# Optimization experiments

Hardware: AMD Instinct MI355X
Metric: run time of the kernel (lower is better)

The kernel has to match this reference:

```python
"""Hybrid parallel-head-group layer for a chunk-causal streaming encoder.

Each layer: RMSNorm -> one combined input projection whose output columns are
partitioned between a forgetting-attention (FoX) head group and an mLSTM head group.
Each group also has its own SiLU gate path. After the mixers run, a per-head RMSNorm
is applied to each group, each group is multiplied by its gate, the groups are
concatenated, and one output projection feeds a residual add. A final RMSNorm follows
the trunk.

Inputs:  x (BATCH, SEQ, D_MODEL) float32, per-layer parameters stacked on a leading DEPTH axis.
Output:  (BATCH, SEQ, D_MODEL)
"""
import jax
import jax.numpy as jnp
from jax import lax
import numpy as np

D_MODEL = 2048
BATCH = 4
SEQ = 4096
DEPTH = 1

CHUNK = 64
Q_BLOCK = 128
NORM_EPS = 1e-6
NEG_INF = -1e30

FOX_HEADS = 8
FOX_HEAD_DIM = D_MODEL // (2 * FOX_HEADS)
FOX_WIDTH = FOX_HEADS * FOX_HEAD_DIM

MLSTM_HEADS = 8
MLSTM_V_DIM = D_MODEL // (2 * MLSTM_HEADS)
MLSTM_QK_DIM = MLSTM_V_DIM // 2
MLSTM_V_WIDTH = MLSTM_HEADS * MLSTM_V_DIM
MLSTM_QK_WIDTH = MLSTM_HEADS * MLSTM_QK_DIM
CONV_WIDTH = 4

MIX_WIDTH = FOX_WIDTH + MLSTM_V_WIDTH

IN_SIZES = (FOX_WIDTH, FOX_WIDTH, FOX_WIDTH, FOX_WIDTH, FOX_HEADS,
            MLSTM_QK_WIDTH, MLSTM_QK_WIDTH, MLSTM_V_WIDTH, MLSTM_V_WIDTH, MLSTM_V_WIDTH,
            MLSTM_HEADS, MLSTM_HEADS)
IN_COLS = sum(IN_SIZES)


def rms_norm(x, g):
    xf = x.astype(jnp.float32)
    y = xf * lax.rsqrt(jnp.mean(xf * xf, axis=-1, keepdims=True) + NORM_EPS)
    return (y * g.astype(jnp.float32)).astype(x.dtype)


def head_rms_norm(y, g):
    h, d = y.shape[1], y.shape[3]
    yf = y.astype(jnp.float32)
    yf = yf * lax.rsqrt(jnp.mean(yf * yf, axis=-1, keepdims=True) + NORM_EPS)
    return (yf * g.reshape(h, d)[None, :, None, :].astype(jnp.float32)).astype(y.dtype)


def to_heads(t, n_heads):
    b, s, w = t.shape
    return t.reshape(b, s, n_heads, w // n_heads).transpose(0, 2, 1, 3)


def from_heads(t):
    b, h, s, d = t.shape
    return t.transpose(0, 2, 1, 3).reshape(b, s, h * d)


def causal_dwconv(u, w, bias):
    s = u.shape[1]
    up = jnp.pad(u, ((0, 0), (CONV_WIDTH - 1, 0), (0, 0)))
    y = up[:, 0:s] * w[0]
    for j in range(1, CONV_WIDTH):
        y = y + up[:, j:j + s] * w[j]
    return y + bias


def fox_attention(q, k, v, f_pre):
    '''Forgetting attention. q, k, v: (B, H, S, d); f_pre: (B, H, S) float32 forget logits.
    logit[t, s] = q_t.k_s / sqrt(d) + sum_{s<j<=t} log sigmoid(f_pre[j]), for s <= t.'''
    b, h, s, d = q.shape
    cum_logf = jnp.cumsum(jax.nn.log_sigmoid(f_pre), axis=-1)
    scale = d ** -0.5
    kpos = jnp.arange(s)

    def block(i):
        start = i * Q_BLOCK
        qb = lax.dynamic_slice_in_dim(q, start, Q_BLOCK, axis=2)
        fq = lax.dynamic_slice_in_dim(cum_logf, start, Q_BLOCK, axis=2)
        logits = jnp.einsum('bhqd,bhkd->bhqk', qb, k).astype(jnp.float32) * scale
        logits = logits + fq[..., :, None] - cum_logf[..., None, :]
        qpos = start + jnp.arange(Q_BLOCK)
        mask = kpos[None, :] <= qpos[:, None]
        p = jax.nn.softmax(jnp.where(mask, logits, NEG_INF), axis=-1)
        return jnp.einsum('bhqk,bhkd->bhqd', p.astype(v.dtype), v)

    out = lax.map(block, jnp.arange(s // Q_BLOCK))
    return out.transpose(1, 2, 0, 3, 4).reshape(b, h, s, d)


def mlstm_chunkwise(q, k, v, i_pre, log_f):
    '''Stabilised mLSTM in chunkwise-parallel form (all float32).
    q, k: (B, H, S, dk) with k pre-scaled by dk^-0.5; v: (B, H, S, dv);
    i_pre: (B, H, S) exponential input gate logits; log_f: (B, H, S) log sigmoid forget gate.
    State per head: C (dv, dk), n (dk), running-max stabiliser m.'''
    b, h, s, dk = q.shape
    dv = v.shape[-1]
    nc = s // CHUNK

    def chunks(t):
        return jnp.moveaxis(t.reshape(b, h, nc, CHUNK, *t.shape[3:]), 2, 0)

    causal = jnp.tril(jnp.ones((CHUNK, CHUNK), dtype=bool))

    def body(carry, inp):
        c_prev, n_prev, m_prev = carry
        qc, kc, vc, ic, fc = inp
        bcum = jnp.cumsum(fc, axis=-1)
        dmat = bcum[..., :, None] - bcum[..., None, :] + ic[..., None, :]
        dmat = jnp.where(causal, dmat, NEG_INF)
        inter = bcum + m_prev[..., None]
        m_t = jnp.maximum(inter, jnp.max(dmat, axis=-1))
        w_intra = jnp.exp(dmat - m_t[..., None])
        w_inter = jnp.exp(inter - m_t)
        sc = jnp.einsum('bhtd,bhsd->bhts', qc, kc) * w_intra
        num = (jnp.einsum('bhts,bhsv->bhtv', sc, vc)
               + w_inter[..., None] * jnp.einsum('bhtd,bhvd->bhtv', qc, c_prev))
        den = jnp.sum(sc, axis=-1) + w_inter * jnp.einsum('bhtd,bhd->bht', qc, n_prev)
        h_t = num / jnp.maximum(jnp.abs(den), jnp.exp(-m_t))[..., None]
        b_last = bcum[..., -1]
        w_s = b_last[..., None] - bcum + ic
        m_new = jnp.maximum(b_last + m_prev, jnp.max(w_s, axis=-1))
        decay = jnp.exp(b_last + m_prev - m_new)
        w_s = jnp.exp(w_s - m_new[..., None])
        c_new = decay[..., None, None] * c_prev + jnp.einsum('bhs,bhsv,bhsd->bhvd', w_s, vc, kc)
        n_new = decay[..., None] * n_prev + jnp.einsum('bhs,bhsd->bhd', w_s, kc)
        return (c_new, n_new, m_new), h_t

    init = (jnp.zeros((b, h, dv, dk), jnp.float32),
            jnp.zeros((b, h, dk), jnp.float32),
            jnp.zeros((b, h), jnp.float32))
    _, hs = lax.scan(body, init, (chunks(q), chunks(k), chunks(v), chunks(i_pre), chunks(log_f)))
    return jnp.moveaxis(hs, 0, 2).reshape(b, h, s, dv)


def setup_inputs(seed: int = 0) -> dict:
    key = jax.random.key(seed)
    ks = jax.random.split(key, 13)
    f32 = jnp.float32
    nrm = jax.random.normal
    x = nrm(ks[0], (BATCH, SEQ, D_MODEL), f32)
    norm_w = 1.0 + 0.02 * nrm(ks[1], (DEPTH, D_MODEL), f32)
    w_in = nrm(ks[2], (DEPTH, D_MODEL, IN_COLS), f32) * D_MODEL ** -0.5
    fox_f_bias = jnp.linspace(2.0, 5.0, FOX_HEADS, dtype=f32)[None, :] + 0.1 * nrm(ks[3], (DEPTH, FOX_HEADS), f32)
    conv_w = nrm(ks[4], (DEPTH, CONV_WIDTH, 2 * MLSTM_QK_WIDTH), f32) * CONV_WIDTH ** -0.5
    conv_b = 0.01 * nrm(ks[5], (DEPTH, 2 * MLSTM_QK_WIDTH), f32)
    mlstm_i_bias = -3.0 + 0.1 * nrm(ks[6], (DEPTH, MLSTM_HEADS), f32)
    mlstm_f_bias = jnp.linspace(3.0, 6.0, MLSTM_HEADS, dtype=f32)[None, :] + 0.1 * nrm(ks[7], (DEPTH, MLSTM_HEADS), f32)
    fox_out_norm_w = 1.0 + 0.02 * nrm(ks[8], (DEPTH, FOX_WIDTH), f32)
    mlstm_out_norm_w = 1.0 + 0.02 * nrm(ks[9], (DEPTH, MLSTM_V_WIDTH), f32)
    w_out = nrm(ks[10], (DEPTH, MIX_WIDTH, D_MODEL), f32) * MIX_WIDTH ** -0.5
    final_norm_w = 1.0 + 0.02 * nrm(ks[11], (D_MODEL,), f32)
    return {'x': x, 'norm_w': norm_w, 'w_in': w_in, 'fox_f_bias': fox_f_bias,
            'conv_w': conv_w, 'conv_b': conv_b, 'mlstm_i_bias': mlstm_i_bias,
            'mlstm_f_bias': mlstm_f_bias, 'fox_out_norm_w': fox_out_norm_w,
            'mlstm_out_norm_w': mlstm_out_norm_w, 'w_out': w_out, 'final_norm_w': final_norm_w}


def reference(x, norm_w, w_in, fox_f_bias, conv_w, conv_b, mlstm_i_bias, mlstm_f_bias,
              fox_out_norm_w, mlstm_out_norm_w, w_out, final_norm_w):
    f32 = jnp.float32
    split_idx = [int(v) for v in np.cumsum(IN_SIZES)[:-1]]
    for l in range(DEPTH):
        h = rms_norm(x, norm_w[l])
        proj = jnp.einsum('bsd,de->bse', h, w_in[l])
        (fq, fk, fv, fz, ff, mq, mk, mv, mo, mz, mi, mf) = jnp.split(proj, split_idx, axis=-1)

        f_pre = (ff + fox_f_bias[l]).astype(f32).transpose(0, 2, 1)
        ya = fox_attention(to_heads(fq, FOX_HEADS), to_heads(fk, FOX_HEADS),
                           to_heads(fv, FOX_HEADS), f_pre)
        ya = from_heads(head_rms_norm(ya, fox_out_norm_w[l])) * jax.nn.silu(fz)

        qk = jax.nn.silu(causal_dwconv(jnp.concatenate([mq, mk], axis=-1), conv_w[l], conv_b[l]))
        q_m = to_heads(qk[..., :MLSTM_QK_WIDTH], MLSTM_HEADS).astype(f32)
        k_m = to_heads(qk[..., MLSTM_QK_WIDTH:], MLSTM_HEADS).astype(f32) * MLSTM_QK_DIM ** -0.5
        v_m = to_heads(mv, MLSTM_HEADS).astype(f32)
        i_pre = (mi + mlstm_i_bias[l]).astype(f32).transpose(0, 2, 1)
        log_f = jax.nn.log_sigmoid((mf + mlstm_f_bias[l]).astype(f32)).transpose(0, 2, 1)
        hb = mlstm_chunkwise(q_m, k_m, v_m, i_pre, log_f)
        hb = (hb * jax.nn.sigmoid(to_heads(mo, MLSTM_HEADS).astype(f32))).astype(x.dtype)
        yb = from_heads(head_rms_norm(hb, mlstm_out_norm_w[l])) * jax.nn.silu(mz)

        y = jnp.concatenate([ya, yb], axis=-1)
        x = x + jnp.einsum('bse,ed->bsd', y, w_out[l])
    return rms_norm(x, final_norm_w)
```

## Files before the change

kernel.hip:

```cpp
#include <hip/hip_runtime.h>
#include <hip/hip_cooperative_groups.h>
#include <cstdio>
#include <cstdint>
namespace cg = cooperative_groups;

constexpr int BATCH = 4, SEQ = 4096, DM = 2048, M_TOK = BATCH * SEQ;
constexpr int NH = 8, HD = 128, DK = 64, CHUNK = 64, NCHUNK = SEQ / CHUNK;
constexpr int IN_COLS = 8216, NMAIN = 8192, NGATE = 32;
constexpr float NORM_EPS = 1e-6f;
constexpr float LOG2E = 1.4426950408889634f;
constexpr float QSCALE = 0.08838834764831845f * 1.4426950408889634f;

constexpr size_t MiB = 1u << 20;
constexpr size_t WS_CTL = 0;
constexpr size_t WS_KNRM = 1 * MiB, WS_KSUF = 1 * MiB + 8192, WS_KBND = 1 * MiB + 16384;
constexpr size_t WS_GATE = 2 * MiB;
constexpr size_t WS_ROWSS = 4 * MiB;
constexpr size_t WS_WGT = 6 * MiB;
constexpr size_t WS_KBIAS = 7 * MiB;
constexpr size_t WS_MST = 9 * MiB;
constexpr size_t WS_NLOC = 10 * MiB;
constexpr size_t WS_NPREV = 11 * MiB;
constexpr size_t WS_GV = 12 * MiB;
constexpr size_t WS_WOUT = 16 * MiB;
constexpr size_t WS_WIN = 32 * MiB;
constexpr size_t WS_QC = 32 * MiB;
constexpr size_t WS_KC = 48 * MiB;
constexpr size_t WS_XN = 64 * MiB;
constexpr size_t WS_Y = 64 * MiB;
constexpr size_t WS_SEC = 128 * MiB;
constexpr size_t SEC_BYTES = 32 * MiB;
constexpr size_t WS_KLOC = 384 * MiB;
constexpr size_t WS_DELTA = 384 * MiB;
constexpr size_t WS_CPREV = 448 * MiB;
constexpr size_t WS_END = 480 * MiB;
enum { SEC_FQ = 0, SEC_FK, SEC_FV, SEC_FZ, SEC_MQK, SEC_MV, SEC_MO, SEC_MZ };

typedef unsigned short bf16;
typedef unsigned v4u __attribute__((ext_vector_type(4)));
typedef unsigned v2u __attribute__((ext_vector_type(2)));
typedef float f32x16 __attribute__((ext_vector_type(16)));
#define LAS __attribute__((address_space(3)))
#define LDS_WAIT() asm volatile("s_waitcnt lgkmcnt(0)" ::: "memory")

__device__ __forceinline__ unsigned f2bf(float f) { unsigned u = __builtin_bit_cast(unsigned, f); return (u + 0x7fffu + ((u >> 16) & 1u)) >> 16; }
typedef float f32x2_t __attribute__((ext_vector_type(2))); typedef __bf16 bf16x2_t __attribute__((ext_vector_type(2)));
__device__ __forceinline__ unsigned pk2(float lo, float hi) { f32x2_t v = {lo, hi}; bf16x2_t b = __builtin_convertvector(v, bf16x2_t); return __builtin_bit_cast(unsigned, b); }
__device__ __forceinline__ float bf2f(unsigned h) { return __builtin_bit_cast(float, (h & 0xffffu) << 16); }
__device__ __forceinline__ float bflo(unsigned w) { return __builtin_bit_cast(float, w << 16); }
__device__ __forceinline__ float bfhi(unsigned w) { return __builtin_bit_cast(float, w & 0xffff0000u); }
__device__ __forceinline__ float wave_sum(float v) {
#pragma unroll
    for (int o = 1; o < 64; o <<= 1) v += __shfl_xor(v, o);
    return v;
}
__device__ __forceinline__ float wave_max(float v) {
#pragma unroll
    for (int o = 1; o < 64; o <<= 1) v = fmaxf(v, __shfl_xor(v, o));
    return v;
}
#define DPP_F(x, old, ctrl, rm, bm) __builtin_bit_cast(float, __builtin_amdgcn_update_dpp(__builtin_bit_cast(int, (float)(old)), __builtin_bit_cast(int, (float)(x)), ctrl, rm, bm, false))
__device__ __forceinline__ float wave_scan_add(float v) {
    float s = v + DPP_F(v, 0.f, 0x111, 0xf, 0xf); s += DPP_F(v, 0.f, 0x112, 0xf, 0xf); s += DPP_F(v, 0.f, 0x113, 0xf, 0xf);
    s += DPP_F(s, 0.f, 0x114, 0xf, 0xe); s += DPP_F(s, 0.f, 0x118, 0xf, 0xc);
    s += DPP_F(s, 0.f, 0x142, 0xa, 0xf); s += DPP_F(s, 0.f, 0x143, 0xc, 0xf);
    return s;
}
__device__ __forceinline__ float wave_scan_max(float v) {
    const float NI = -__builtin_inff();
    float s = fmaxf(v, DPP_F(v, NI, 0x111, 0xf, 0xf)); s = fmaxf(s, DPP_F(v, NI, 0x112, 0xf, 0xf)); s = fmaxf(s, DPP_F(v, NI, 0x113, 0xf, 0xf));
    s = fmaxf(s, DPP_F(s, NI, 0x114, 0xf, 0xe)); s = fmaxf(s, DPP_F(s, NI, 0x118, 0xf, 0xc));
    s = fmaxf(s, DPP_F(s, NI, 0x142, 0xa, 0xf)); s = fmaxf(s, DPP_F(s, NI, 0x143, 0xc, 0xf));
    return s;
}
__device__ __forceinline__ float logsigmoidf(float x) { return fminf(x, 0.f) - log1pf(expf(-fabsf(x))); }
__device__ __forceinline__ float siluf(float x) { return x / (1.f + expf(-x)); }
__device__ __forceinline__ float sigmoidf_(float x) { return 1.f / (1.f + expf(-x)); }

namespace pg8 {
#define PG8_LAS __attribute__((address_space(3)))
typedef unsigned short bf16_t;
typedef short bf16x8 __attribute__((ext_vector_type(8)));
typedef float f32x4 __attribute__((ext_vector_type(4)));
typedef unsigned u32x4 __attribute__((ext_vector_type(4)));
constexpr int BM = 256, BK = 64, HALF = 128, HTB = HALF * BK * 2  , STAGE_BYTES = 8 * HTB, NXCD = 8, WGM = 4;

__host__ __device__ __forceinline__ int lds_byte(int r, int c) { const int st = (r >> 4) * 2 + (c >> 5), rr = r & 15, cc = c & 31, ob = rr * 64 + cc * 2; return st * 1024 + (ob ^ (((ob >> 9) & 1) << 5)); }
__host__ __device__ __forceinline__ void stage_rc(int b, int& R, int& C) { const int st = b / 1024, sb = b % 1024, swz = sb ^ (((sb >> 9) & 1) << 5); R = (st >> 1) * 16 + swz / 64; C = (st & 1) * 32 + (swz % 64) / 2; }
__host__ __device__ __forceinline__ int perm32(int rho) { const int n = rho >> 4, i = rho & 15; return 8 * (i >> 2) + 4 * n + (i & 3); }

struct Unit { int pm, pn; };
struct Gemm { const bf16_t* A; const bf16_t* Bt; int M, N, K; };

struct StaticOrder {
    int nM, nN, nwg, G, c;
    __host__ __device__ void init(int M, int N, int G_, int c_) { nM = M / BM; nN = N / BM; nwg = nM * nN; G = G_; c = c_; }
    __host__ __device__ bool next(int i, Unit& u) const {
        const long L = (long)i * G + c; if (L >= nwg) return false;
        int wgid = (int)L; { const int q = nwg / NXCD, r = nwg % NXCD, xcd = wgid % NXCD, off = wgid / NXCD; wgid = (xcd < r ? xcd * (q + 1) : r * (q + 1) + (xcd - r) * q) + off; }
        const int nig = WGM * nN, gid = wgid / nig, fm = gid * WGM, gsz = (nM - fm) < WGM ? (nM - fm) : WGM;
        u.pm = fm + ((wgid % nig) % gsz); u.pn = (wgid % nig) / gsz; return true;
    }
    __device__ __forceinline__ void a_ready(const Unit&) const {}
    __device__ __forceinline__ void done(const Unit&) const {}
};

__device__ __forceinline__ unsigned cvt_pk_bf16(float lo, float hi) { return pk2(lo, hi); }

struct XcdColOrder {
    int nM, nN, G, c;
    __host__ __device__ void init(int M, int N, int G_, int c_) { nM = M / BM; nN = N / BM; G = G_; c = c_; }
    __host__ __device__ bool next(int i, Unit& u) const {
        const int x = c & 7, j = c >> 3, per = nN >> 3, rows = (G >> 3) / per;
        u.pn = x * per + j / rows; u.pm = i * rows + j % rows; return u.pm < nM;
    }
    __device__ __forceinline__ void a_ready(const Unit&) const {}
    __device__ __forceinline__ void done(const Unit&) const {}
};

struct EpiProj {
    static constexpr bool PERM = true, AFTER_DRAIN = false;
    unsigned char* secbase; float qscale;
    __device__ __forceinline__ void operator()(const f32x4 (&acc)[2][2][4][2], const Unit& u, int wr, int wc, int fr, int fq) const {
        const int sec = u.pn >> 2, t4 = u.pn & 3;
        const int row0 = u.pm * BM + wr * 64 + fr;
        bf16_t* base = (bf16_t*)(secbase + (size_t)sec * (32u << 20));
        const float sc = sec == 0 ? qscale : 1.f;
        size_t rstride, bjstride, off0;
        if (sec < 3) {
            const int b = row0 >> 12, s0 = row0 & 4095;
            rstride = 128; bjstride = (size_t)4096 * 128; off0 = ((size_t)(b * 8 + t4 * 2) * 4096 + s0) * 128 + wc * 32 + 8 * fq;
        } else {
            rstride = 1024; bjstride = 128; off0 = (size_t)row0 * 1024 + t4 * 256 + wc * 32 + 8 * fq;
        }
#pragma unroll
        for (int ai = 0; ai < 2; ++ai)
#pragma unroll
            for (int m = 0; m < 4; ++m) { bf16_t* rowp = base + off0 + (size_t)(ai * HALF + m * 16) * rstride;
#pragma unroll
                for (int bj = 0; bj < 2; ++bj) { f32x4 v0 = acc[ai][bj][m][0] * sc, v1 = acc[ai][bj][m][1] * sc;
                    u32x4 w; w.x = cvt_pk_bf16(v0[0], v0[1]); w.y = cvt_pk_bf16(v0[2], v0[3]); w.z = cvt_pk_bf16(v1[0], v1[1]); w.w = cvt_pk_bf16(v1[2], v1[3]);
                    __builtin_nontemporal_store(w, (u32x4*)(rowp + bj * bjstride)); } }
    }
};
struct EpiOut {
    static constexpr bool PERM = true, AFTER_DRAIN = false;
    bf16_t* delta;
    __device__ __forceinline__ void operator()(const f32x4 (&acc)[2][2][4][2], const Unit& u, int wr, int wc, int fr, int fq) const {
        const int row0 = u.pm * BM + wr * 64 + fr; bf16_t* base = delta + (size_t)row0 * 2048 + u.pn * BM + wc * 32 + 8 * fq;
#pragma unroll
        for (int ai = 0; ai < 2; ++ai)
#pragma unroll
            for (int m = 0; m < 4; ++m) { bf16_t* rowp = base + (size_t)(ai * HALF + m * 16) * 2048;
#pragma unroll
                for (int bj = 0; bj < 2; ++bj) { const f32x4 v0 = acc[ai][bj][m][0], v1 = acc[ai][bj][m][1];
                    u32x4 w; w.x = cvt_pk_bf16(v0[0], v0[1]); w.y = cvt_pk_bf16(v0[2], v0[3]); w.z = cvt_pk_bf16(v1[0], v1[1]); w.w = cvt_pk_bf16(v1[2], v1[3]);
                    *(u32x4*)(rowp + bj * HALF) = w; } }
    }
};

template <class Epi, class Sched, bool ALIGN_EPI = false, bool SP2 = false>
__device__ __forceinline__ void gemm_phase(PG8_LAS unsigned char* lds, const Gemm g, const Sched& S, const Epi& E) {
    const int tid = threadIdx.x, wid = __builtin_amdgcn_readfirstlane(tid >> 6), lane = tid & 63, wr = wid >> 2, wc = wid & 3, fr = lane & 15, fq = lane >> 4;
    const int K = g.K, nt = K / BK;
    unsigned voffA[2], voffB[2];
#pragma unroll
    for (int i = 0; i < 2; ++i) { int R, C; stage_rc(tid * 16 + i * 8192, R, C); const int Rb = Epi::PERM ? ((R & ~31) + perm32(R & 31)) : R;
        voffA[i] = (unsigned)(R * K + C) * 2u; voffB[i] = (unsigned)(Rb * K + C) * 2u; }
    const size_t kstep = (size_t)(BK * 2);
    const size_t hstep = (size_t)HALF * K * 2;
    const size_t tstep = 2 * hstep;
    const unsigned ldsw = (unsigned)wid * 1024u;
    const int aoff = lds_byte(wr * 64 + fr, fq * 8), boff = lds_byte(wc * 32 + fr, fq * 8);
#define PG8_SA(b, h) (((b) * 2 + (h)) * HTB)
#define PG8_SB(b, h) ((4 + (b) * 2 + (h)) * HTB)
#define PG8_STAGE(bufoff, gbase, voff) do { _Pragma("unroll") for (int _i = 0; _i < 2; ++_i) \
        __builtin_amdgcn_global_load_lds((const unsigned*)((const char*)(gbase) + (voff)[_i]), (PG8_LAS unsigned*)(lds + (bufoff) + ldsw + _i * 8192), 16, 0, 0); } while (0)
#define PG8_LDA(dst, b, h) do { _Pragma("unroll") for (int m = 0; m < 4; ++m) _Pragma("unroll") for (int k = 0; k < 2; ++k) dst[m][k] = *(const PG8_LAS bf16x8*)(lds + PG8_SA(b, h) + aoff + m * 2048 + k * 1024); } while (0)
#define PG8_LDB(dst, b, h) do { _Pragma("unroll") for (int n = 0; n < 2; ++n) _Pragma("unroll") for (int k = 0; k < 2; ++k) dst[n][k] = *(const PG8_LAS bf16x8*)(lds + PG8_SB(b, h) + boff + n * 2048 + k * 1024); } while (0)
#define PG8_MMA(ai, bj, At, Bt) do { __builtin_amdgcn_s_setprio(1); _Pragma("unroll") for (int m = 0; m < 4; ++m) _Pragma("unroll") for (int n = 0; n < 2; ++n) _Pragma("unroll") for (int k = 0; k < 2; ++k) \
        acc[ai][bj][m][n] = __builtin_amdgcn_mfma_f32_16x16x32_bf16(Bt[n][k], At[m][k], acc[ai][bj][m][n], 0, 0, 0); __builtin_amdgcn_s_setprio(0); } while (0)
#define PG8_WAIT_V(n) asm volatile("s_waitcnt vmcnt(" #n ")" ::: "memory")
#define PG8_WAIT_L(n) asm volatile("s_waitcnt lgkmcnt(" #n ")" ::: "memory")
#define PG8_BAR __builtin_amdgcn_s_barrier()
#define PG8_SCHED __builtin_amdgcn_sched_barrier(0)
    Unit cur, nxt; int ui = 0;
    if (!S.next(0, cur)) return;
    f32x4 acc[2][2][4][2];
#pragma unroll
    for (int a = 0; a < 2; ++a)
#pragma unroll
        for (int b = 0; b < 2; ++b)
#pragma unroll
            for (int m = 0; m < 4; ++m)
#pragma unroll
                for (int n = 0; n < 2; ++n) acc[a][b][m][n] = (f32x4){0.f, 0.f, 0.f, 0.f};
    bf16x8 At[4][2], B0[2][2], B1[2][2];
    const char* cA = (const char*)g.A + (size_t)cur.pm * tstep; const char* cB = (const char*)g.Bt + (size_t)cur.pn * tstep;
    S.a_ready(cur);
    if constexpr (SP2) {
        PG8_STAGE(PG8_SB(0, 0), cB, voffB); PG8_STAGE(PG8_SB(0, 1), cB + hstep, voffB); PG8_STAGE(PG8_SA(0, 0), cA, voffA); PG8_STAGE(PG8_SA(0, 1), cA + hstep, voffA);
        if (wr == 1) PG8_BAR;
        PG8_WAIT_V(2); PG8_BAR;
        PG8_STAGE(PG8_SB(1, 0), cB + kstep, voffB); PG8_STAGE(PG8_SA(1, 0), cA + kstep, voffA); PG8_STAGE(PG8_SB(1, 1), cB + hstep + kstep, voffB);
        PG8_WAIT_V(6); PG8_BAR;
    } else {
        PG8_STAGE(PG8_SB(0, 0), cB, voffB); PG8_STAGE(PG8_SA(0, 0), cA, voffA); PG8_STAGE(PG8_SB(0, 1), cB + hstep, voffB); PG8_STAGE(PG8_SA(0, 1), cA + hstep, voffA);
        if (wr == 1) PG8_BAR;
        PG8_WAIT_V(4); PG8_BAR;
        PG8_STAGE(PG8_SB(1, 0), cB + kstep, voffB); PG8_STAGE(PG8_SA(1, 0), cA + kstep, voffA); PG8_STAGE(PG8_SB(1, 1), cB + hstep + kstep, voffB);
        PG8_WAIT_V(6); PG8_BAR;
    }
    for (;;) {
        const bool has_next = S.next(ui + 1, nxt);
        const char* nA = has_next ? (const char*)g.A + (size_t)nxt.pm * tstep : cA; const char* nB = has_next ? (const char*)g.Bt + (size_t)nxt.pn * tstep : cB;
        for (int t = 0; t < nt; t += 2) {
            const bool last = (t == nt - 2);
            const char* a1 = cA + (size_t)(t + 1) * kstep;
            const char* a2 = last ? nA : cA + (size_t)(t + 2) * kstep; const char* b2 = last ? nB : cB + (size_t)(t + 2) * kstep;
            const char* a3 = a2 + kstep; const char* b3 = b2 + kstep;
            if (last && has_next) S.a_ready(nxt);
            if constexpr (SP2) {
            PG8_LDB(B0, 0, 0); PG8_LDB(B1, 0, 1); PG8_SCHED; PG8_LDA(At, 0, 0); PG8_STAGE(PG8_SA(1, 1), a1 + hstep, voffA);
            PG8_WAIT_V(8); PG8_WAIT_L(0); PG8_BAR; PG8_MMA(0, 0, At, B0); PG8_MMA(0, 1, At, B1); PG8_BAR; PG8_SCHED;
            PG8_LDA(At, 0, 1); PG8_STAGE(PG8_SB(0, 0), b2, voffB); PG8_STAGE(PG8_SB(0, 1), b2 + hstep, voffB); PG8_STAGE(PG8_SA(0, 0), a2, voffA);
            PG8_WAIT_V(8); PG8_WAIT_L(0); PG8_BAR; PG8_MMA(1, 0, At, B0); PG8_MMA(1, 1, At, B1); PG8_BAR; PG8_SCHED;
            PG8_LDB(B0, 1, 0); PG8_LDB(B1, 1, 1); PG8_SCHED; PG8_LDA(At, 1, 0); PG8_STAGE(PG8_SA(0, 1), a2 + hstep, voffA);
            PG8_WAIT_V(8); PG8_WAIT_L(0); PG8_BAR; PG8_MMA(0, 0, At, B0); PG8_MMA(0, 1, At, B1); PG8_BAR; PG8_SCHED;
            PG8_LDA(At, 1, 1); PG8_STAGE(PG8_SB(1, 0), b3, voffB); PG8_STAGE(PG8_SB(1, 1), b3 + hstep, voffB); PG8_STAGE(PG8_SA(1, 0), a3, voffA);
            PG8_WAIT_V(8); PG8_WAIT_L(0); PG8_BAR; PG8_MMA(1, 0, At, B0); PG8_MMA(1, 1, At, B1); PG8_BAR; PG8_SCHED;
            } else {
            PG8_LDB(B0, 0, 0); PG8_SCHED; PG8_LDA(At, 0, 0); PG8_STAGE(PG8_SA(1, 1), a1 + hstep, voffA);
            PG8_WAIT_L(8); PG8_BAR; PG8_WAIT_L(0); PG8_MMA(0, 0, At, B0); PG8_BAR; PG8_SCHED;
            PG8_LDB(B1, 0, 1); PG8_STAGE(PG8_SB(0, 0), b2, voffB);
            PG8_BAR; PG8_WAIT_L(0); PG8_MMA(0, 1, At, B1); PG8_BAR;
            PG8_LDA(At, 0, 1); PG8_STAGE(PG8_SA(0, 0), a2, voffA);
            PG8_BAR; PG8_WAIT_L(0); PG8_MMA(1, 0, At, B0); PG8_BAR; PG8_SCHED;
            PG8_STAGE(PG8_SB(0, 1), b2 + hstep, voffB);
            PG8_WAIT_V(6); PG8_BAR; PG8_MMA(1, 1, At, B1); PG8_BAR;
            PG8_LDB(B0, 1, 0); PG8_SCHED; PG8_LDA(At, 1, 0); PG8_STAGE(PG8_SA(0, 1), a2 + hstep, voffA);
            PG8_WAIT_L(8); PG8_BAR; PG8_WAIT_L(0); PG8_MMA(0, 0, At, B0); PG8_BAR; PG8_SCHED;
            PG8_LDB(B1, 1, 1); PG8_STAGE(PG8_SB(1, 0), b3, voffB);
            PG8_BAR; PG8_WAIT_L(0); PG8_MMA(0, 1, At, B1); PG8_BAR;
            PG8_LDA(At, 1, 1); PG8_STAGE(PG8_SA(1, 0), a3, voffA);
            PG8_BAR; PG8_WAIT_L(0); PG8_MMA(1, 0, At, B0); PG8_BAR; PG8_SCHED;
            PG8_STAGE(PG8_SB(1, 1), b3 + hstep, voffB);
            PG8_WAIT_V(6); PG8_BAR; PG8_MMA(1, 1, At, B1); PG8_BAR;
            }
        }
        if constexpr (ALIGN_EPI) { if (wr == 0) PG8_BAR; }
        if constexpr (!Epi::AFTER_DRAIN) { E(acc, cur, wr, wc, fr, fq); S.done(cur); }
        if (!has_next) break;
#pragma unroll
        for (int a = 0; a < 2; ++a)
#pragma unroll
            for (int b = 0; b < 2; ++b)
#pragma unroll
                for (int m = 0; m < 4; ++m)
#pragma unroll
                    for (int n = 0; n < 2; ++n) acc[a][b][m][n] = (f32x4){0.f, 0.f, 0.f, 0.f};
        cur = nxt; cA = nA; cB = nB; ++ui;
        if constexpr (ALIGN_EPI) { if (wr == 1) PG8_BAR; }
    }
    PG8_WAIT_V(0);
    if constexpr (!ALIGN_EPI) { if (wr == 0) PG8_BAR; }
    PG8_BAR;
    if constexpr (Epi::AFTER_DRAIN) { E.fused(acc, cur, wr, wc, fr, fq, lds, wid, lane); S.done(cur); }
#undef PG8_SA
#undef PG8_SB
#undef PG8_STAGE
#undef PG8_LDA
#undef PG8_LDB
#undef PG8_MMA
#undef PG8_WAIT_V
#undef PG8_WAIT_L
#undef PG8_BAR
#undef PG8_SCHED
}
}
struct Args { const float* in[12]; float* out; unsigned char* ws; int ph_lo, ph_hi, flags, pad; };
enum { IN_X = 0, IN_NORMW, IN_WIN, IN_FOXFB, IN_CONVW, IN_CONVB, IN_MIB, IN_MFB, IN_FOXNW, IN_MNW, IN_WOUT, IN_FINW };
constexpr int NWAVES = 8, NTHREADS = 512;
constexpr int LDS_BYTES = 147456;

__device__ __forceinline__ void p0_transpose_gate(const float* W, int ldw, int k0, bf16* WT, int K, LAS float* scr, int lane) {
    const int n_ = lane & 31; const int sc = n_ < 8 ? 4096 + n_ : n_ < 16 ? 8200 + (n_ - 8) : n_ < 24 ? 8208 + (n_ - 16) : -1;
#pragma unroll 8
    for (int i = 0; i < 32; ++i) { const int kk = 2 * i + (lane >> 5); scr[kk * 33 + (lane & 31)] = sc >= 0 ? W[(size_t)(k0 + kk) * ldw + sc] : 0.f; }
    LDS_WAIT(); asm volatile("" ::: "memory");
    const int c = lane & 7;
#pragma unroll
    for (int j = 0; j < 4; ++j) { const int n = (lane >> 3) + 8 * j; const LAS float* s = scr + (8 * c) * 33 + n;
        v4u o; o.x = pk2(s[0 * 33], s[1 * 33]); o.y = pk2(s[2 * 33], s[3 * 33]); o.z = pk2(s[4 * 33], s[5 * 33]); o.w = pk2(s[6 * 33], s[7 * 33]);
        *(v4u*)(WT + (size_t)n * K + k0 + 8 * c) = o; }
    LDS_WAIT(); asm volatile("" ::: "memory");
}
struct XRow { pg8::f32x4 v[8]; };
__device__ __forceinline__ void xrow_load(XRow& R, const float* x, int m, int lane) {
    const pg8::f32x4* xr = (const pg8::f32x4*)(x + (size_t)m * DM) + 2 * lane;
#pragma unroll
    for (int j = 0; j < 4; ++j) { R.v[2 * j] = xr[128 * j]; R.v[2 * j + 1] = xr[128 * j + 1]; }
}
__device__ __forceinline__ void xrow_store(const XRow& R, const pg8::f32x4 (&g)[8], bf16* XN, int m, int lane) {
    float s = 0.f;
#pragma unroll
    for (int j = 0; j < 8; ++j) s += (R.v[j][0] * R.v[j][0] + R.v[j][1] * R.v[j][1]) + (R.v[j][2] * R.v[j][2] + R.v[j][3] * R.v[j][3]);
    const float rstd = 1.0f / sqrtf(wave_sum(s) * (1.f / DM) + NORM_EPS);
    v4u* o = (v4u*)(XN + (size_t)m * DM) + lane;
#pragma unroll
    for (int j = 0; j < 4; ++j) { const pg8::f32x4 a0 = R.v[2 * j] * rstd * g[2 * j], a1 = R.v[2 * j + 1] * rstd * g[2 * j + 1];
        v4u w; w.x = pk2(a0[0], a0[1]); w.y = pk2(a0[2], a0[3]); w.z = pk2(a1[0], a1[1]); w.w = pk2(a1[2], a1[3]); o[64 * j] = w; }
}
struct TTile { const float* src; bf16* dst; int ldw; };
__device__ __forceinline__ void ttile_load(const TTile& t, pg8::f32x4 (&r)[8], int wave, int lane) {
#pragma unroll
    for (int i = 0; i < 8; ++i) r[i] = *(const pg8::f32x4*)(t.src + (size_t)(8 * i + wave) * t.ldw + 4 * lane);
}
__device__ __forceinline__ void phase_prep(const Args& a, LAS unsigned char* lds, int nblk, int blk) {
    const int tid = threadIdx.x, lane = tid & 63, wave = tid >> 6;
    const int gw = blk * NWAVES + wave, NGW = nblk * NWAVES;
    const float* win = a.in[IN_WIN]; const float* wout = a.in[IN_WOUT];
    bf16* WIN_T = (bf16*)(a.ws + WS_WIN); bf16* WG_T = (bf16*)(a.ws + WS_WGT); bf16* WOUT_T = (bf16*)(a.ws + WS_WOUT);
    constexpr int T_MAIN = 32 * 32, T_OUT = 32 * 8, NTILES = T_MAIN + T_OUT, TP = 260;
    LAS float* tile = (LAS float*)lds;
#define P0_DECODE(it_, T_) do { int r_ = (it_); if (r_ < T_MAIN) { const int kb = r_ >> 5, n0 = 256 * (r_ & 31); T_.src = win + (size_t)(64 * kb) * IN_COLS + (n0 < 4096 ? n0 : n0 + 8); T_.dst = WIN_T + (size_t)n0 * DM + 64 * kb; T_.ldw = IN_COLS; } \
        else { r_ -= T_MAIN; const int kb = r_ >> 3, n0 = 256 * (r_ & 7); T_.src = wout + (size_t)(64 * kb) * DM + n0; T_.dst = WOUT_T + (size_t)n0 * DM + 64 * kb; T_.ldw = DM; } } while (0)
    if (!(a.flags & 1)) {
        TTile T; pg8::f32x4 r[8];
        int it = blk; if (it < NTILES) { P0_DECODE(it, T); ttile_load(T, r, wave, lane); }
        for (; it < NTILES; it += nblk) {
#pragma unroll
            for (int i = 0; i < 8; ++i) { const int k = 8 * i + wave; *(LAS pg8::f32x4*)(tile + k * TP + ((4 * lane + 4 * i) & 255)) = r[i]; }
            const bf16* dummy = nullptr; (void)dummy;
            bf16* dst = T.dst;
            const int itn = it + nblk; { const int itc = itn < NTILES ? itn : it; P0_DECODE(itc, T); ttile_load(T, r, wave, lane); } __builtin_amdgcn_sched_barrier(0);
            __syncthreads();
            const int c = lane & 7;
#pragma unroll
            for (int j = 0; j < 4; ++j) { const int n = 32 * wave + 8 * j + (lane >> 3); const LAS float* s = tile + (8 * c) * TP + ((n + 4 * c) & 255);
                v4u o; o.x = pk2(s[0 * TP], s[1 * TP]); o.y = pk2(s[2 * TP], s[3 * TP]); o.z = pk2(s[4 * TP], s[5 * TP]); o.w = pk2(s[6 * TP], s[7 * TP]);
                *(v4u*)(dst + (size_t)n * DM + 8 * c) = o; }
            __syncthreads();
        }
        if (gw < 32) p0_transpose_gate(win, IN_COLS, 64 * gw, WG_T, DM, (LAS float*)(lds + wave * 16384), lane);
        __syncthreads();
    }
#undef P0_DECODE
    const float* x = a.in[IN_X]; bf16* XN = (bf16*)(a.ws + WS_XN);
    pg8::f32x4 g[8];
    { const pg8::f32x4* wr = (const pg8::f32x4*)a.in[IN_NORMW] + 2 * lane;
#pragma unroll
      for (int j = 0; j < 4; ++j) { g[2 * j] = wr[128 * j]; g[2 * j + 1] = wr[128 * j + 1]; } }
    XRow R0, R1, R2, R3;
    int m = (a.flags & 2) ? M_TOK : gw;
#define XLD(R_, m_) do { xrow_load(R_, x, (m_) < M_TOK ? (m_) : M_TOK - 1, lane); __builtin_amdgcn_sched_barrier(0); } while (0)
#define XST(R_, m_) do { if ((m_) < M_TOK) xrow_store(R_, g, XN, (m_), lane); __builtin_amdgcn_sched_barrier(0); } while (0)
    XLD(R0, m); XLD(R1, m + NGW); XLD(R2, m + 2 * NGW);
    for (; m < M_TOK; m += 4 * NGW) {
        XLD(R3, m + 3 * NGW); XST(R0, m);
        XLD(R0, m + 4 * NGW); XST(R1, m + NGW);
        XLD(R1, m + 5 * NGW); XST(R2, m + 2 * NGW);
        XLD(R2, m + 6 * NGW); XST(R3, m + 3 * NGW);
    }
#undef XLD
#undef XST
}

__device__ __forceinline__ void gate_unit(const Args& a, LAS unsigned char* lds, int c) {
    const int tid = threadIdx.x, lane = tid & 63, wave = tid >> 6, r32 = lane & 31, hi = lane >> 5;
    const bf16* XN = (const bf16*)(a.ws + WS_XN); const bf16* WG_T = (const bf16*)(a.ws + WS_WGT);
    f32x16 acc0 = {}, acc1 = {};
    const bf16* a0 = XN + (size_t)(64 * c + r32) * DM + 256 * wave + 8 * hi; const bf16* a1 = a0 + (size_t)32 * DM;
    const bf16* bp = WG_T + (size_t)r32 * DM + 256 * wave + 8 * hi;
#pragma unroll 8
    for (int ks = 0; ks < 16; ++ks) {
        const pg8::bf16x8 A0 = *(const pg8::bf16x8*)(a0 + 16 * ks), A1 = *(const pg8::bf16x8*)(a1 + 16 * ks), Bf = *(const pg8::bf16x8*)(bp + 16 * ks);
        acc0 = __builtin_amdgcn_mfma_f32_32x32x16_bf16(A0, Bf, acc0, 0, 0, 0);
        acc1 = __builtin_amdgcn_mfma_f32_32x32x16_bf16(A1, Bf, acc1, 0, 0, 0);
    }
    LAS float* part = (LAS float*)lds;
#pragma unroll
    for (int r = 0; r < 16; ++r) { const int row = (r & 3) + 8 * (r >> 2) + 4 * hi;
        part[(wave * 64 + row) * 32 + r32] = acc0[r]; part[(wave * 64 + 32 + row) * 32 + r32] = acc1[r]; }
    __syncthreads();
    float* G = (float*)(a.ws + WS_GATE);
    for (int e = tid; e < 64 * 32; e += NTHREADS) { const int row = e >> 5, j = e & 31; float s = 0.f;
#pragma unroll
        for (int w = 0; w < 8; ++w) s += part[(w * 64 + row) * 32 + j];
        float v;
        if (j < 8) v = logsigmoidf(s + a.in[IN_FOXFB][j]); else if (j < 16) v = s + a.in[IN_MIB][j - 8]; else if (j < 24) v = logsigmoidf(s + a.in[IN_MFB][j - 16]); else v = 0.f;
        G[(size_t)(64 * c + row) * 32 + j] = v; }
    __syncthreads();
}

__device__ __forceinline__ void fox_cumsum_item(const Args& a, LAS unsigned char* lds, int it) {
    const int tid = threadIdx.x, lane = tid & 63, wave = tid >> 6; const int bh = it >> 3, part = it & 7, b = bh >> 3, h = bh & 7;
    const float* G = (const float*)(a.ws + WS_GATE) + (size_t)b * SEQ * 32 + h; bf16* KB = (bf16*)(a.ws + WS_KBIAS);
    LAS float* wtot = (LAS float*)lds;
    const int s = part * 512 + tid;
    const float v = G[(size_t)s * 32];
    float pre = 0.f;
    for (int j = 0; j < part; ++j) pre += G[(size_t)(j * 512 + tid) * 32];
    const float incl = wave_scan_add(v);
    pre = wave_sum(pre);
    if (lane == 63) wtot[wave] = incl;
    if (lane == 0) wtot[8 + wave] = pre;
    __syncthreads();
    float base = 0.f;
#pragma unroll
    for (int w = 0; w < 8; ++w) { base += wtot[8 + w]; if (w < wave) base += wtot[w]; }
    const float kb2 = -(base + incl) * LOG2E;
    const unsigned h1 = f2bf(kb2); const float r1 = kb2 - bf2f(h1); const unsigned h2 = f2bf(r1); const float r2 = r1 - bf2f(h2); const unsigned h3 = f2bf(r2);
    v4u o; o.x = h1 | (h2 << 16); o.y = h3; o.z = 0u; o.w = 0u;
    *(v4u*)(KB + ((size_t)bh * SEQ + s) * 8) = o;
    if ((s & 63) == 63) ((float*)(a.ws + WS_KBND))[bh * 64 + (s >> 6)] = kb2 + 0.01f;
    __syncthreads();
}

struct ORow { pg8::f32x4 v[8]; v4u d[4]; };
__device__ __forceinline__ void orow_load(ORow& R, const float* x, const bf16* delta, int m, int lane) {
    const pg8::f32x4* xr = (const pg8::f32x4*)(x + (size_t)m * DM) + 2 * lane; const v4u* dr = (const v4u*)(delta + (size_t)m * DM) + lane;
#pragma unroll
    for (int j = 0; j < 4; ++j) { R.v[2 * j] = xr[128 * j]; R.v[2 * j + 1] = xr[128 * j + 1]; R.d[j] = dr[64 * j]; }
}
__device__ __forceinline__ void orow_store(ORow& R, const pg8::f32x4 (&g)[8], float* out, int m, int lane) {
    float s = 0.f;
#pragma unroll
    for (int j = 0; j < 4; ++j) { const v4u d = R.d[j];
        R.v[2 * j] += (pg8::f32x4){bflo(d.x), bfhi(d.x), bflo(d.y), bfhi(d.y)}; R.v[2 * j + 1] += (pg8::f32x4){bflo(d.z), bfhi(d.z), bflo(d.w), bfhi(d.w)};
        const pg8::f32x4 a0 = R.v[2 * j], a1 = R.v[2 * j + 1];
        s += ((a0[0] * a0[0] + a0[1] * a0[1]) + (a0[2] * a0[2] + a0[3] * a0[3])) + ((a1[0] * a1[0] + a1[1] * a1[1]) + (a1[2] * a1[2] + a1[3] * a1[3])); }
    const float rstd = 1.0f / sqrtf(wave_sum(s) * (1.f / DM) + NORM_EPS);
    pg8::f32x4* o = (pg8::f32x4*)(out + (size_t)m * DM) + 2 * lane;
#pragma unroll
    for (int j = 0; j < 4; ++j) { o[128 * j] = R.v[2 * j] * rstd * g[2 * j]; o[128 * j + 1] = R.v[2 * j + 1] * rstd * g[2 * j + 1]; }
}
__device__ __forceinline__ void phase_final(const Args& a, int nblk, int blk) {
    const int tid = threadIdx.x, lane = tid & 63, wave = tid >> 6; const int gw = blk * NWAVES + wave, NGW = nblk * NWAVES;
    const bf16* delta = (const bf16*)(a.ws + WS_DELTA); const float* x = a.in[IN_X];
    pg8::f32x4 g[8];
    { const pg8::f32x4* wr = (const pg8::f32x4*)a.in[IN_FINW] + 2 * lane;
#pragma unroll
      for (int j = 0; j < 4; ++j) { g[2 * j] = wr[128 * j]; g[2 * j + 1] = wr[128 * j + 1]; } }
    ORow RA, RB;
    int m = gw; orow_load(RA, x, delta, m < M_TOK ? m : M_TOK - 1, lane);
    for (; m < M_TOK; m += 2 * NGW) {
        const int mb = m + NGW, mc = m + 2 * NGW;
        orow_load(RB, x, delta, mb < M_TOK ? mb : M_TOK - 1, lane); __builtin_amdgcn_sched_barrier(0);
        orow_store(RA, g, a.out, m, lane); __builtin_amdgcn_sched_barrier(0);
        orow_load(RA, x, delta, mc < M_TOK ? mc : M_TOK - 1, lane); __builtin_amdgcn_sched_barrier(0);
        if (mb < M_TOK) orow_store(RB, g, a.out, mb, lane);
        __builtin_amdgcn_sched_barrier(0);
    }
}

namespace fox {
typedef short bf16x8 __attribute__((ext_vector_type(8)));
typedef short s16x4 __attribute__((ext_vector_type(4)));
typedef float f32x16 __attribute__((ext_vector_type(16)));
typedef unsigned u32x4 __attribute__((ext_vector_type(4)));
typedef LAS char* lptr;
constexpr int D = 128, NW = 8, QBLK = 32, KVBLK = 64, QB = NW * QBLK;
constexpr int SHM_V = KVBLK * D * 2, SHM_K = KVBLK * D * 2;
constexpr int OFF_V = 0, OFF_K = 2 * SHM_V, OFF_WS = 2 * SHM_V + 2 * SHM_K, OFF_KB = OFF_WS + NW * 64 * 4, OFF_VOTE = OFF_KB + 2 * 1024, LDS_NEED = OFF_VOTE + 64;
constexpr int OFF_KSUF = 73728;
constexpr float THR2 = 11.5f;
#define KSWZ(row, colB) ((row) * 256 + ((colB) ^ (((row) & 7) << 4)))
#define SBAR() __builtin_amdgcn_sched_barrier(0)
__device__ __forceinline__ int v_st(int k, int c) { const int kk = (k & ~0xC) | ((k & 4) << 1) | ((k & 8) >> 1); return ((kk >> 3) * 4 + (c >> 5)) * 512 + ((kk & 7) * 32 + (c & 31)) * 2; }
__device__ __forceinline__ int v_rd_base(int lane) { return ((lane & 3) << 3) | (((lane >> 2) & 3) << 6) | (((lane >> 4) & 1) << 5) | (((lane >> 5) & 1) << 8); }
constexpr int v_rd_off(int d0, int ks, int half) { return d0 * 512 + ks * 4096 + half * 2048; }
__device__ __forceinline__ int crow(int r, int hi) { return (r & 3) + 8 * (r >> 2) + 4 * hi; }
__device__ __forceinline__ unsigned cvtpk(float lo, float hi) { return pk2(lo, hi); }
__device__ __forceinline__ void mask_tile(f32x16& p0, f32x16& p1, int dq) {
    const float NEG = -__builtin_inff();
#pragma unroll
    for (int r = 0; r < 16; ++r) { const int c = (r & 3) + 8 * (r >> 2);
        if (dq - c < 0) p0[r] = NEG;
        if (dq - c - 32 < 0) p1[r] = NEG; }
}
__device__ __forceinline__ void partialSM(f32x16& p0, f32x16& p1, float& m_reg, float& mn, float& alpha) {
    float pmax = p0[0];
#pragma unroll
    for (int r = 1; r < 16; ++r) pmax = fmaxf(pmax, p0[r]);
#pragma unroll
    for (int r = 0; r < 16; ++r) pmax = fmaxf(pmax, p1[r]);
    { auto rr = __builtin_amdgcn_permlane32_swap(__float_as_uint(pmax), __float_as_uint(pmax), false, false);
      pmax = fmaxf(__uint_as_float(rr[0]), __uint_as_float(rr[1])); }
    if (__builtin_expect(__all((pmax - m_reg) <= THR2), 1)) { mn = m_reg; alpha = 1.f; }
    else { mn = fmaxf(m_reg, pmax); alpha = __builtin_amdgcn_exp2f(m_reg - mn); m_reg = mn; }
#pragma unroll
    for (int r = 0; r < 16; ++r) p0[r] = p0[r] - mn;
#pragma unroll
    for (int r = 0; r < 16; ++r) p1[r] = p1[r] - mn;
#pragma unroll
    for (int r = 0; r < 16; ++r) p0[r] = __builtin_amdgcn_exp2f(p0[r]);
}
__device__ __forceinline__ void finishSM(f32x16& p0, f32x16& p1, float alpha, float& l_reg, bf16x8& pa0, bf16x8& pa1, bf16x8& pa2, bf16x8& pa3) {
#pragma unroll
    for (int r = 0; r < 16; ++r) p1[r] = __builtin_amdgcn_exp2f(p1[r]);
    float ps = 0;
#pragma unroll
    for (int r = 0; r < 16; ++r) ps += p0[r];
#pragma unroll
    for (int r = 0; r < 16; ++r) ps += p1[r];
    { auto rr = __builtin_amdgcn_permlane32_swap(__float_as_uint(ps), __float_as_uint(ps), false, false);
      ps = __uint_as_float(rr[0]) + __uint_as_float(rr[1]); }
    l_reg = l_reg * alpha + ps;
#define PK4(P, B_, OUT) do { unsigned a0 = cvtpk(P[B_+0], P[B_+1]), a1 = cvtpk(P[B_+2], P[B_+3]);                          \
        unsigned b0 = cvtpk(P[B_+4], P[B_+5]), b1 = cvtpk(P[B_+6], P[B_+7]);                                             \
        auto r0 = __builtin_amdgcn_permlane32_swap(a0, b0, false, false); auto r1 = __builtin_amdgcn_permlane32_swap(a1, b1, false, false); \
        u32x4 w = {r0[0], r1[0], r0[1], r1[1]}; OUT = __builtin_bit_cast(bf16x8, w); } while (0)
    PK4(p0, 0, pa0); PK4(p0, 8, pa1); PK4(p1, 0, pa2); PK4(p1, 8, pa3);
#undef PK4
}
template <int KB>
__device__ __forceinline__ void qkt(f32x16& p0, f32x16& p1, lptr lds, int r32, int hi, const bf16x8* qr, bf16x8 qone) {
    p0 = f32x16{}; p1 = f32x16{};
    __builtin_amdgcn_s_setprio(1);
    lptr kb[4];
#pragma unroll
    for (int dd = 0; dd < 4; ++dd) kb[dd] = lds + OFF_K + KB * SHM_K + KSWZ(r32, (dd * 16 + hi * 8) * 2);
#pragma unroll
    for (int d0 = 0; d0 < 8; ++d0) { lptr a = kb[d0 & 3] + (d0 >> 2) * 128;
        bf16x8 b0 = *(const LAS bf16x8*)(a);
        bf16x8 b1 = *(const LAS bf16x8*)(a + 32 * 256);
        p0 = __builtin_amdgcn_mfma_f32_32x32x16_bf16(b0, qr[d0], p0, 0, 0, 0);
        p1 = __builtin_amdgcn_mfma_f32_32x32x16_bf16(b1, qr[d0], p1, 0, 0, 0); }
    { lptr a = lds + OFF_KB + KB * 1024 + r32 * 16;
        bf16x8 b0 = *(const LAS bf16x8*)(a);
        bf16x8 b1 = *(const LAS bf16x8*)(a + 512);
        p0 = __builtin_amdgcn_mfma_f32_32x32x16_bf16(b0, qone, p0, 0, 0, 0);
        p1 = __builtin_amdgcn_mfma_f32_32x32x16_bf16(b1, qone, p1, 0, 0, 0); }
    __builtin_amdgcn_s_setprio(0);
}
template <int VB>
__device__ __forceinline__ void pv_tile(f32x16* o, int vb0, bf16x8 pa0, bf16x8 pa1, bf16x8 pa2, bf16x8 pa3) {
#define TRRD(dst, off) asm volatile("ds_read_b64_tr_b16 %0, %1 offset:%2" : "=&v"(dst) : "v"(vb0), "i"(off) : "memory")
#define PV_D0(d0) do { s16x4 l0, l1, l2, l3, h0, h1, h2, h3; constexpr int b_ = OFF_V + VB * SHM_V + v_rd_off(d0, 0, 0); \
        TRRD(l0, b_); TRRD(h0, b_ + 2048); TRRD(l1, b_ + 4096); TRRD(h1, b_ + 6144); TRRD(l2, b_ + 8192); TRRD(h2, b_ + 10240); TRRD(l3, b_ + 12288); TRRD(h3, b_ + 14336); \
        asm volatile("s_waitcnt lgkmcnt(0)" ::: "memory"); SBAR();   \
        o[d0] = __builtin_amdgcn_mfma_f32_32x32x16_bf16(pa0, (bf16x8){l0[0], l0[1], l0[2], l0[3], h0[0], h0[1], h0[2], h0[3]}, o[d0], 0, 0, 0);   \
        o[d0] = __builtin_amdgcn_mfma_f32_32x32x16_bf16(pa1, (bf16x8){l1[0], l1[1], l1[2], l1[3], h1[0], h1[1], h1[2], h1[3]}, o[d0], 0, 0, 0);   \
        o[d0] = __builtin_amdgcn_mfma_f32_32x32x16_bf16(pa2, (bf16x8){l2[0], l2[1], l2[2], l2[3], h2[0], h2[1], h2[2], h2[3]}, o[d0], 0, 0, 0);   \
        o[d0] = __builtin_amdgcn_mfma_f32_32x32x16_bf16(pa3, (bf16x8){l3[0], l3[1], l3[2], l3[3], h3[0], h3[1], h3[2], h3[3]}, o[d0], 0, 0, 0); } while (0)
    __builtin_amdgcn_s_setprio(1); PV_D0(0); PV_D0(1); PV_D0(2); PV_D0(3); __builtin_amdgcn_s_setprio(0);
#undef PV_D0
#undef TRRD
}
struct BlockRef { const bf16* Q; const bf16* K; const bf16* V; const bf16* KB; const LAS float* ksuf; const float* kbnd; int P0; int tok0; int h; };
struct Seam { bf16x8 qr[8]; bf16x8 st_v0, st_v1, st_k0, st_k1; u32x4 st_kb; };
#define VMW() asm volatile("s_waitcnt vmcnt(0)" ::: "memory")
#define BL128(rs, vo, so) __builtin_bit_cast(bf16x8, __builtin_amdgcn_raw_buffer_load_b128(rs, (int)(vo), (int)(so), 0))
#define SLOAD_H(k0) do { const int so_ = (k0) * 256; S.st_v0 = BL128(rsV, voffKV, so_); S.st_v1 = BL128(rsV, voffKV, so_ + 8192);              \
                         S.st_k0 = BL128(rsK, voffKV, so_); S.st_k1 = BL128(rsK, voffKV, so_ + 8192); \
                         S.st_kb = __builtin_amdgcn_raw_buffer_load_b128(rsB, lane * 16, (k0) * 16, 0); } while (0)
#define SWRITE_HK(bf) do { *(LAS bf16x8*)(lds + OFF_K + (bf) * SHM_K + kws) = S.st_k0; *(LAS bf16x8*)(lds + OFF_K + (bf) * SHM_K + kws + 32 * 256) = S.st_k1; \
                         if (wid == 0) *(LAS u32x4*)(lds + OFF_KB + (bf) * 1024 + lane * 16) = S.st_kb; } while (0)
#define SWRITE_HV(bf) do { *(LAS bf16x8*)(lds + OFF_V + (bf) * SHM_V + vst0) = S.st_v0; *(LAS bf16x8*)(lds + OFF_V + (bf) * SHM_V + vst1) = S.st_v1; } while (0)
#define SWRITE_H(bf) do { SWRITE_HV(bf); SWRITE_HK(bf); } while (0)
__device__ __forceinline__ __amdgpu_buffer_rsrc_t mk_rsrc(const void* p, unsigned bytes) {
    const unsigned long long v = (unsigned long long)p; const unsigned lo = __builtin_amdgcn_readfirstlane((unsigned)v), hi = __builtin_amdgcn_readfirstlane((unsigned)(v >> 32));
    return __builtin_amdgcn_make_buffer_rsrc((void*)(((unsigned long long)hi << 32) | lo), 0, bytes, 0x00020000);
}
struct EpiParams { const float* g; const bf16* FZ; bf16* Y; };
__device__ __forceinline__ void block(const BlockRef& cur, lptr lds, const EpiParams& E, unsigned* ctr, int blk, LAS int* slot) {
    Seam S;
    const int tid = threadIdx.x, wid = __builtin_amdgcn_readfirstlane(tid >> 6), lane = tid & 63, r32 = lane & 31, hi = lane >> 5;
    const int NT = (cur.P0 + QB) / KVBLK;
    int NTe = NT;
    LAS int* vote = (LAS int*)(lds + OFF_VOTE);
    const int qlo = cur.P0 + wid * QBLK, qm = qlo + r32 - 4 * hi;
    LAS float* ws = (LAS float*)(lds + OFF_WS) + wid * 64; LAS float* li_l = ws; LAS float* al_l = ws + 32;
    float m_reg = -1e30f, l_reg = 0; f32x16 o[4] = {};
    const int sr = tid >> 4, sc = (tid & 15) * 8, vst0 = v_st(sr, sc), vst1 = v_st(32 + sr, sc), kws = KSWZ(sr, sc * 2);
    const int vb0 = (int)(uintptr_t)(lds) + v_rd_base(lane);
    const __amdgpu_buffer_rsrc_t rsK = mk_rsrc(cur.K, SEQ * 256), rsV = mk_rsrc(cur.V, SEQ * 256), rsB = mk_rsrc(cur.KB, SEQ * 16), rsQ = mk_rsrc(cur.Q, QB * 256);
    const int voffKV = (sr * D + sc) * 2;
    bf16x8 qone; { u32x4 w = {hi ? 0u : 0x3F803F80u, hi ? 0u : 0x00003F80u, 0u, 0u}; qone = __builtin_bit_cast(bf16x8, w); }
#define RESC(a) do { if (__any((a) < 1.f)) { if (hi == 0) al_l[r32] = (a); asm volatile("s_waitcnt lgkmcnt(0)" ::: "memory");              \
                     _Pragma("unroll") for (int d_ = 0; d_ < 4; ++d_) _Pragma("unroll") for (int r = 0; r < 16; ++r) o[d_][r] *= al_l[crow(r, hi)]; } } while (0)
#define KBASE(t) ((NT - 1 - (t)) * KVBLK)
#define MASKT(P0_, P1_, t) do { const int kb_ = KBASE(t); if (kb_ + KVBLK - 1 > qlo) mask_tile(P0_, P1_, qm - kb_); } while (0)
    f32x16 pA0, pA1, pB0, pB1; float mnA, mnB, alA, alB; bf16x8 pa0, pa1, pa2, pa3;
    { const int voffQ = ((wid * QBLK + r32) * D + hi * 8) * 2;
#pragma unroll
      for (int d0 = 0; d0 < 8; ++d0) S.qr[d0] = BL128(rsQ, voffQ, d0 * 32); }
    float qn;
    { float ssq = 0.f;
#pragma unroll
      for (int d0 = 0; d0 < 8; ++d0) { const u32x4 w = __builtin_bit_cast(u32x4, S.qr[d0]);
          ssq += (bflo(w.x) * bflo(w.x) + bfhi(w.x) * bfhi(w.x)) + (bflo(w.y) * bflo(w.y) + bfhi(w.y) * bfhi(w.y)) + (bflo(w.z) * bflo(w.z) + bfhi(w.z) * bfhi(w.z)) + (bflo(w.w) * bflo(w.w) + bfhi(w.w) * bfhi(w.w)); }
      auto rr = __builtin_amdgcn_permlane32_swap(__float_as_uint(ssq), __float_as_uint(ssq), false, false);
      qn = sqrtf(__uint_as_float(rr[0]) + __uint_as_float(rr[1])) * 1.001f; }
    SLOAD_H(KBASE(0)); VMW(); SWRITE_HK(0);
    __syncthreads();
    SWRITE_HV(0); SBAR();
    SLOAD_H(KBASE(1));
    SBAR(); qkt<0>(pA0, pA1, lds, r32, hi, S.qr, qone);
    MASKT(pA0, pA1, 0); partialSM(pA0, pA1, m_reg, mnA, alA);
    VMW(); SWRITE_H(1);
    __syncthreads();
#define HALF_STEP(PX0, PX1, mnX, alX, PY0, PY1, alY, t, KB, VB, SB, VOTE) do {                                                      \
        SBAR(); qkt<KB>(PX0, PX1, lds, r32, hi, S.qr, qone);                                             \
        finishSM(PY0, PY1, alY, l_reg, pa0, pa1, pa2, pa3); SBAR();                                                           \
        if ((t) + 1 < NTe) { SLOAD_H(KBASE((t) + 1)); SBAR(); }                                               \
        pv_tile<VB>(o, vb0, pa0, pa1, pa2, pa3); MASKT(PX0, PX1, (t)); partialSM(PX0, PX1, m_reg, mnX, alX);                                        \
        const int jj_ = NT - 1 - ((t) + 2);                                                                                   \
        if (VOTE && jj_ >= 0) { const bool sk_ = __all(qn * cur.ksuf[jj_] + cur.kbnd[jj_] - m_reg < -152.f); if (lane == 0) vote[wid] = sk_ ? 1 : 0; }                      \
        __syncthreads();                                                                                                      \
        if ((t) + 1 < NTe) { VMW(); SWRITE_H(SB); }                                                                          \
        if (VOTE && jj_ >= 0) { const int v_ = vote[lane & 7]; if (__all(v_ != 0)) NTe = (t) + 2; }                                          \
        RESC(alX); __syncthreads(); } while (0)
    for (int t = 1; t + 1 < NTe; t += 2) {
        HALF_STEP(pB0, pB1, mnB, alB, pA0, pA1, alA, t, 1, 0, 0, false);
        HALF_STEP(pA0, pA1, mnA, alA, pB0, pB1, alB, t + 1, 0, 1, 1, true);
    }
    SBAR(); qkt<1>(pB0, pB1, lds, r32, hi, S.qr, qone); SBAR();
    finishSM(pA0, pA1, alA, l_reg, pa0, pa1, pa2, pa3); SBAR();
    pv_tile<0>(o, vb0, pa0, pa1, pa2, pa3);
    MASKT(pB0, pB1, NTe - 1); partialSM(pB0, pB1, m_reg, mnB, alB); __syncthreads(); RESC(alB);
    finishSM(pB0, pB1, alB, l_reg, pa0, pa1, pa2, pa3); SBAR(); pv_tile<1>(o, vb0, pa0, pa1, pa2, pa3);
    SBAR();
    if (tid == 0) { int it_ = -1;
        for (int k_ = 0; k_ < 8; ++k_) { const int q_ = (blk + k_) & 7; const unsigned i_ = atomicAdd(&ctr[q_ * 64], 1u); if (i_ < 64u) { it_ = q_ * 64 + (int)i_; break; } }
        *slot = it_; }
    if (hi == 0) li_l[r32] = l_reg; asm volatile("s_waitcnt lgkmcnt(0)" ::: "memory");
    {
        LAS float* stg = (LAS float*)(lds + OFF_K) + wid * 1024;
        int lane_o = lane; asm volatile("" : "+v"(lane_o));
        const int erow = lane_o >> 3, seg = lane_o & 7;
        const float* gp = E.g + cur.h * 128 + seg * 16;
        pg8::f32x4 g4[4];
#pragma unroll
        for (int j = 0; j < 4; ++j) g4[j] = *(const pg8::f32x4*)(gp + 4 * j);
        const unsigned trow = (unsigned)(cur.tok0 + wid * QBLK);
#pragma unroll
        for (int p = 0; p < 4; ++p) {
            const unsigned tokr = trow + 8u * p + (unsigned)erow;
            const bf16* zp = E.FZ + (tokr * 1024u + (unsigned)(cur.h * 128 + seg * 16));
            const u32x4 z0 = *(const u32x4*)zp, z1 = *(const u32x4*)(zp + 8);
#pragma unroll
            for (int rr = 0; rr < 4; ++rr) { const int r = 4 * p + rr; const float rl = __builtin_amdgcn_rcpf(li_l[crow(r, hi)]);
#pragma unroll
                for (int d0 = 0; d0 < 4; ++d0) stg[(rr + 4 * hi) * 128 + d0 * 32 + r32] = o[d0][r] * rl; }
            asm volatile("s_waitcnt lgkmcnt(0)" ::: "memory");
            float x[16]; float ss = 0.f;
#pragma unroll
            for (int j = 0; j < 4; ++j) { const pg8::f32x4 v = *(const LAS pg8::f32x4*)(stg + erow * 128 + seg * 16 + 4 * j); x[4 * j] = v[0]; x[4 * j + 1] = v[1]; x[4 * j + 2] = v[2]; x[4 * j + 3] = v[3];
                ss += (v[0] * v[0] + v[1] * v[1]) + (v[2] * v[2] + v[3] * v[3]); }
            asm volatile("s_waitcnt lgkmcnt(0)" ::: "memory");
            ss += __shfl_xor(ss, 1); ss += __shfl_xor(ss, 2); ss += __shfl_xor(ss, 4);
            const float rs = 1.0f / sqrtf(ss * (1.f / 128.f) + NORM_EPS);
            float zf[16]; zf[0] = bflo(z0.x); zf[1] = bfhi(z0.x); zf[2] = bflo(z0.y); zf[3] = bfhi(z0.y); zf[4] = bflo(z0.z); zf[5] = bfhi(z0.z); zf[6] = bflo(z0.w); zf[7] = bfhi(z0.w);
            zf[8] = bflo(z1.x); zf[9] = bfhi(z1.x); zf[10] = bflo(z1.y); zf[11] = bfhi(z1.y); zf[12] = bflo(z1.z); zf[13] = bfhi(z1.z); zf[14] = bflo(z1.w); zf[15] = bfhi(z1.w);
            float y[16];
#pragma unroll
            for (int e = 0; e < 16; ++e) y[e] = x[e] * rs * g4[e >> 2][e & 3] * (zf[e] * __builtin_amdgcn_rcpf(1.f + __builtin_amdgcn_exp2f(-zf[e] * LOG2E)));
            u32x4 o0, o1; o0.x = cvtpk(y[0], y[1]); o0.y = cvtpk(y[2], y[3]); o0.z = cvtpk(y[4], y[5]); o0.w = cvtpk(y[6], y[7]);
            o1.x = cvtpk(y[8], y[9]); o1.y = cvtpk(y[10], y[11]); o1.z = cvtpk(y[12], y[13]); o1.w = cvtpk(y[14], y[15]);
            bf16* yp = E.Y + (tokr * 2048u + (unsigned)(cur.h * 128 + seg * 16));
            *(u32x4*)yp = o0; *(u32x4*)(yp + 8) = o1;
        }
    }
    __syncthreads();
#undef RESC
#undef KBASE
#undef MASKT
#undef HALF_STEP
}
#undef VMW
#undef BL128
#undef SLOAD_H
#undef SWRITE_HK
#undef SWRITE_HV
#undef SWRITE_H
#undef KSWZ
#undef SBAR
__device__ __forceinline__ BlockRef make_ref(const Args& a, lptr lds, int bh, int qb) {
    BlockRef r; const size_t hb = (size_t)bh * SEQ * 128;
    r.Q = (const bf16*)(a.ws + WS_SEC + SEC_FQ * SEC_BYTES) + hb + (size_t)qb * QB * 128;
    r.K = (const bf16*)(a.ws + WS_SEC + SEC_FK * SEC_BYTES) + hb; r.V = (const bf16*)(a.ws + WS_SEC + SEC_FV * SEC_BYTES) + hb;
    r.KB = (const bf16*)(a.ws + WS_KBIAS) + (size_t)bh * SEQ * 8;
    r.ksuf = (const LAS float*)(lds + OFF_KSUF) + bh * 64; r.kbnd = (const float*)(a.ws + WS_KBND) + bh * 64;
    r.P0 = qb * QB; r.tok0 = (bh >> 3) * SEQ + qb * QB; r.h = bh & 7; return r;
}
__device__ __forceinline__ void phase(const Args& a, lptr lds, int nblk, int blk) {
    const EpiParams E{a.in[IN_FOXNW], (const bf16*)(a.ws + WS_SEC + SEC_FZ * SEC_BYTES), (bf16*)(a.ws + WS_Y)};
    unsigned* ctr = (unsigned*)(a.ws + WS_CTL) + 1024; LAS int* slot = (LAS int*)(lds + OFF_VOTE + 32);
    {
        const int lane = threadIdx.x & 63, w4 = (threadIdx.x >> 6) * 4; float v[4];
#pragma unroll
        for (int k = 0; k < 4; ++k) v[k] = ((const float*)(a.ws + WS_KNRM))[(w4 + k) * 64 + lane];
#pragma unroll
        for (int k = 0; k < 4; ++k) ((LAS float*)(lds + OFF_KSUF))[(w4 + k) * 64 + lane] = wave_scan_max(v[k]);
    }
    if (threadIdx.x == 0) { int item = -1;
        for (int k = 0; k < 8; ++k) { const int q = (blk + k) & 7; const unsigned i = atomicAdd(&ctr[q * 64], 1u); if (i < 64u) { item = q * 64 + (int)i; break; } }
        *slot = item; }
    __syncthreads();
    for (;;) {
        const int item = __builtin_amdgcn_readfirstlane(*slot);
        if (item < 0) break;
        const int q = item >> 6, i = item & 63, qb = 15 - (i >> 2), sl = i & 3;
        const int h = (((q & 1) ? 0x7421 : 0x6530) >> (4 * sl)) & 0xF, bh = (q >> 1) * 8 + h;
        const BlockRef cur = make_ref(a, lds, bh, qb);
        block(cur, lds, E, ctr, blk, slot);
    }
    __syncthreads();
}
__device__ __forceinline__ void knorm_pass(const Args& a, int nblk, int blk) {
    const int tid = threadIdx.x, lane = tid & 63, wave = tid >> 6; const int gw = blk * NW + wave, NGW = nblk * NW;
    const bf16* FK = (const bf16*)(a.ws + WS_SEC + SEC_FK * SEC_BYTES); float* KN = (float*)(a.ws + WS_KNRM);
    for (int it = gw; it < BATCH * NH * 64; it += NGW) {
        const u32x4* kr = (const u32x4*)(FK + (size_t)it * 64 * 128) + lane;
        u32x4 w[16];
#pragma unroll
        for (int c = 0; c < 16; ++c) w[c] = kr[64 * c];
        float mx = 0.f;
#pragma unroll
        for (int c = 0; c < 16; ++c) { const u32x4 v = w[c];
            float ss = (bflo(v.x) * bflo(v.x) + bfhi(v.x) * bfhi(v.x)) + (bflo(v.y) * bflo(v.y) + bfhi(v.y) * bfhi(v.y)) + (bflo(v.z) * bflo(v.z) + bfhi(v.z) * bfhi(v.z)) + (bflo(v.w) * bflo(v.w) + bfhi(v.w) * bfhi(v.w));
            ss += __shfl_xor(ss, 1); ss += __shfl_xor(ss, 2); ss += __shfl_xor(ss, 4); ss += __shfl_xor(ss, 8);
            mx = fmaxf(mx, ss); }
        mx = fmaxf(mx, __shfl_xor(mx, 16)); mx = fmaxf(mx, __shfl_xor(mx, 32));
        if (lane == 0) KN[it] = sqrtf(mx) * 1.001f;
    }
}
}

namespace ml {
typedef short bf16x8 __attribute__((ext_vector_type(8)));
typedef short s16x4 __attribute__((ext_vector_type(4)));
typedef float f32x16 __attribute__((ext_vector_type(16)));
typedef unsigned u32x4 __attribute__((ext_vector_type(4)));
typedef LAS char* lptr;
constexpr int ROWP = 144;
__device__ __forceinline__ int crow(int r, int hi) { return (r & 3) + 8 * (r >> 2) + 4 * hi; }
__device__ __forceinline__ int t_st(int k, int c) { const int kk = (k & ~0xC) | ((k & 4) << 1) | ((k & 8) >> 1); return ((kk >> 3) * 4 + (c >> 5)) * 512 + ((kk & 7) * 32 + (c & 31)) * 2; }
__device__ __forceinline__ int t_rd_base(int lane) { return ((lane & 3) << 3) | (((lane >> 2) & 3) << 6) | (((lane >> 4) & 1) << 5) | (((lane >> 5) & 1) << 8); }
#define TRFRAG(dst, addr, ks) do { s16x4 l_, h_; asm volatile("ds_read_b64_tr_b16 %0, %1 offset:%2" : "=&v"(l_) : "v"(addr), "i"((ks) * 4096) : "memory"); \
        asm volatile("ds_read_b64_tr_b16 %0, %1 offset:%2" : "=&v"(h_) : "v"(addr), "i"((ks) * 4096 + 2048) : "memory"); \
        asm volatile("s_waitcnt lgkmcnt(0)" ::: "memory"); __builtin_amdgcn_sched_barrier(0); \
        dst = (bf16x8){l_[0], l_[1], l_[2], l_[3], h_[0], h_[1], h_[2], h_[3]}; } while (0)
__device__ __forceinline__ void unpack8(const u32x4 r, float* f) { f[0] = bflo(r.x); f[1] = bfhi(r.x); f[2] = bflo(r.y); f[3] = bfhi(r.y); f[4] = bflo(r.z); f[5] = bfhi(r.z); f[6] = bflo(r.w); f[7] = bfhi(r.w); }

__device__ __forceinline__ float fexp(float x) { return __builtin_amdgcn_exp2f(x * LOG2E); }
__device__ __forceinline__ float fsigmoid(float x) { return __builtin_amdgcn_rcpf(1.f + fexp(-x)); }
__device__ __forceinline__ float rdlane63(float v) { return __builtin_bit_cast(float, __builtin_amdgcn_readlane(__builtin_bit_cast(int, v), 63)); }
struct M1Pre { u32x4 raw[5]; u32x4 vr[2]; pg8::f32x4 cw[8]; pg8::f32x4 cb[2]; float lf, ig; };
__device__ __forceinline__ void m1_load(const Args& a, int g, M1Pre& P) {
    const int tid = threadIdx.x; const int bh = g >> 6, c = g & 63, b = bh >> 3, h = bh & 7; const int s0 = c * 64, tok0 = b * SEQ + s0;
    const int cgp = tid & 15, trow = tid >> 4, tA = 2 * trow; const int ch = (cgp >= 8 ? 512 : 0) + h * 64 + (cgp & 7) * 8;
    const bf16* MQK = (const bf16*)(a.ws + WS_SEC + SEC_MQK * SEC_BYTES);
#pragma unroll
    for (int j = 0; j < 5; ++j) { const int s = s0 + tA - 3 + j; P.raw[j] = *(const u32x4*)(MQK + (size_t)(tok0 + tA - 3 + j + (s < 0 ? 3 : 0)) * 1024 + ch); }
    const bf16* MV = (const bf16*)(a.ws + WS_SEC + SEC_MV * SEC_BYTES);
#pragma unroll
    for (int i = 0; i < 2; ++i) { const int ci = tid + 512 * i, s = ci >> 4, vc = (ci & 15) * 8; P.vr[i] = *(const u32x4*)(MV + (size_t)(tok0 + s) * 1024 + h * 128 + vc); }
    const float* cw = a.in[IN_CONVW] + ch; const float* cb = a.in[IN_CONVB] + ch;
#pragma unroll
    for (int j = 0; j < 4; ++j) { P.cw[2 * j] = *(const pg8::f32x4*)(cw + j * 1024); P.cw[2 * j + 1] = *(const pg8::f32x4*)(cw + j * 1024 + 4); }
    P.cb[0] = *(const pg8::f32x4*)cb; P.cb[1] = *(const pg8::f32x4*)(cb + 4);
    if (tid < 64) { const float* G = (const float*)(a.ws + WS_GATE); P.lf = G[(size_t)(tok0 + tid) * 32 + 16 + h]; P.ig = G[(size_t)(tok0 + tid) * 32 + 8 + h]; }
}
__device__ __forceinline__ void m1_phase(const Args& a, lptr lds, int nblk, int blk) {
    const int tid = threadIdx.x, lane = tid & 63, wid = __builtin_amdgcn_readfirstlane(tid >> 6), r32 = lane & 31, hi = lane >> 5;
    constexpr int NITEM = BATCH * NH * NCHUNK;
    LAS float* wgt = (LAS float*)(lds + 49152); LAS float* npart = (LAS float*)(lds + 49408);
    int g = blk; if (g >= NITEM) return;
    M1Pre P; m1_load(a, g, P);
    const int cgp = tid & 15, trow = tid >> 4, tA = 2 * trow; const bool isk = cgp >= 8; const int d0 = (cgp & 7) * 8;
    int par = 0;
    for (;;) {
        const int bh = g >> 6, c = g & 63, b = bh >> 3, h = bh & 7; const int s0 = c * 64; (void)b; (void)h;
        const int KOFF = 16384 + par * 16384;
        if (wid == 0) {
            const float bc = wave_scan_add(P.lf);
            const float bl = rdlane63(bc), w = bl - bc + P.ig, amax = rdlane63(wave_scan_max(w));
            wgt[lane] = fexp(w - amax);
            float* MST = (float*)(a.ws + WS_MST);
            if (lane == 0) { MST[(size_t)g * 4 + 0] = amax; MST[(size_t)g * 4 + 1] = bl; }
            const float u = P.ig - bc; const float gm = wave_scan_max(u);
            float* GV = (float*)(a.ws + WS_GV) + (size_t)g * 192; GV[lane] = bc; GV[64 + lane] = gm; GV[128 + lane] = u;
        }
        float yA[8], yB[8];
        {
            float u[5][8];
#pragma unroll
            for (int j = 0; j < 5; ++j) { unpack8(P.raw[j], u[j]); if (s0 + tA - 3 + j < 0) {
#pragma unroll
                for (int e = 0; e < 8; ++e) u[j][e] = 0.f; } }
            const float osc = isk ? 0.125f : 1.f;
#pragma unroll
            for (int e = 0; e < 8; ++e) { const float w0 = P.cw[e >> 2][e & 3], w1 = P.cw[2 + (e >> 2)][e & 3], w2 = P.cw[4 + (e >> 2)][e & 3], w3 = P.cw[6 + (e >> 2)][e & 3], bb = P.cb[e >> 2][e & 3];
                float sA = u[0][e] * w0; sA += u[1][e] * w1; sA += u[2][e] * w2; sA += u[3][e] * w3; sA += bb;
                float sB = u[1][e] * w0; sB += u[2][e] * w1; sB += u[3][e] * w2; sB += u[4][e] * w3; sB += bb;
                yA[e] = sA * fsigmoid(sA) * osc; yB[e] = sB * fsigmoid(sB) * osc; }
            u32x4 oA, oB; oA.x = pk2(yA[0], yA[1]); oA.y = pk2(yA[2], yA[3]); oA.z = pk2(yA[4], yA[5]); oA.w = pk2(yA[6], yA[7]);
            oB.x = pk2(yB[0], yB[1]); oB.y = pk2(yB[2], yB[3]); oB.z = pk2(yB[4], yB[5]); oB.w = pk2(yB[6], yB[7]);
            bf16* dst = (bf16*)(a.ws + (isk ? WS_KC : WS_QC)) + ((size_t)bh * SEQ + s0 + tA) * 64 + d0;
            *(u32x4*)dst = oA; *(u32x4*)(dst + 64) = oB;
            if (isk) { *(LAS u32x4*)(lds + KOFF + t_st(tA, d0)) = oA; *(LAS u32x4*)(lds + KOFF + t_st(tA + 1, d0)) = oB;
                float fa[8], fb[8]; unpack8(oA, fa); unpack8(oB, fb);
#pragma unroll
                for (int e = 0; e < 8; ++e) { yA[e] = fa[e]; yB[e] = fb[e]; } }
        }
        const u32x4 vr0 = P.vr[0], vr1 = P.vr[1];
        const int gnext = g + nblk; const bool more = gnext < NITEM;
        m1_load(a, more ? gnext : g, P);
        __syncthreads();
        {   const float wA = wgt[tA], wB = wgt[tA + 1];
#pragma unroll
            for (int e = 0; e < 8; ++e) { float p = isk ? (wA * yA[e] + wB * yB[e]) : 0.f; p += __shfl_xor(p, 16); p += __shfl_xor(p, 32); if (lane >= 8 && lane < 16) npart[wid * 64 + d0 + e] = p; }
#pragma unroll
            for (int i = 0; i < 2; ++i) { const int ci = tid + 512 * i, s = ci >> 4, vc = (ci & 15) * 8; const float ws_ = wgt[s]; float f[8]; unpack8(i ? vr1 : vr0, f);
                u32x4 o; o.x = pk2(f[0] * ws_, f[1] * ws_); o.y = pk2(f[2] * ws_, f[3] * ws_); o.z = pk2(f[4] * ws_, f[5] * ws_); o.w = pk2(f[6] * ws_, f[7] * ws_);
                *(LAS u32x4*)(lds + t_st(s, vc)) = o; } }
        __syncthreads();
        {
            const int vb = wid & 3, db = wid >> 2;
            const int va = (int)(uintptr_t)lds + t_rd_base(lane) + vb * 512, ka = (int)(uintptr_t)lds + KOFF + t_rd_base(lane) + db * 512;
            f32x16 acc = {};
            bf16x8 A, Bf;
            TRFRAG(A, va, 0); TRFRAG(Bf, ka, 0); acc = __builtin_amdgcn_mfma_f32_32x32x16_bf16(A, Bf, acc, 0, 0, 0);
            TRFRAG(A, va, 1); TRFRAG(Bf, ka, 1); acc = __builtin_amdgcn_mfma_f32_32x32x16_bf16(A, Bf, acc, 0, 0, 0);
            TRFRAG(A, va, 2); TRFRAG(Bf, ka, 2); acc = __builtin_amdgcn_mfma_f32_32x32x16_bf16(A, Bf, acc, 0, 0, 0);
            TRFRAG(A, va, 3); TRFRAG(Bf, ka, 3); acc = __builtin_amdgcn_mfma_f32_32x32x16_bf16(A, Bf, acc, 0, 0, 0);
            bf16* KL = (bf16*)(a.ws + WS_KLOC) + (size_t)g * 8192;
#pragma unroll
            for (int r = 0; r < 16; ++r) { const float nb = __shfl_xor(acc[r], 1); if ((r32 & 1) == 0) *(unsigned*)(KL + (vb * 32 + crow(r, hi)) * 64 + db * 32 + r32) = pk2(acc[r], nb); }
        }
        if (tid < 64) { float n = 0.f;
#pragma unroll
            for (int w = 0; w < 8; ++w) n += npart[w * 64 + tid];
            ((float*)(a.ws + WS_NLOC))[(size_t)g * 64 + tid] = n; }
        if (!more) break;
        g = gnext; par ^= 1;
    }
    __syncthreads();
}

__device__ __forceinline__ float rdlane(float v, int l) { return __builtin_bit_cast(float, __builtin_amdgcn_readlane(__builtin_bit_cast(int, v), l)); }
template <bool NST> __device__ __forceinline__ void m2_item_t(const Args& a, int vb) {
    const int tid = threadIdx.x, lane = tid & 63;
    const int bh = vb >> 3, e0 = ((vb & 7) * 512 + tid) * 2;
    const unsigned* KL = (const unsigned*)((const bf16*)(a.ws + WS_KLOC) + (size_t)bh * 64 * 8192 + e0); unsigned* CP = (unsigned*)((bf16*)(a.ws + WS_CPREV) + (size_t)bh * 64 * 8192 + e0);
    float* MST = (float*)(a.ws + WS_MST) + (size_t)bh * 64 * 4;
    const float2 ab = *(const float2*)(MST + lane * 4);
    unsigned kl[64]; float nl[NST ? 64 : 1];
#pragma unroll
    for (int j = 0; j < 64; ++j) kl[j] = KL[(size_t)j * 4096];
    if (NST) { const float* NL = (const float*)(a.ws + WS_NLOC) + (size_t)bh * 64 * 64 + lane;
#pragma unroll
        for (int j = 0; j < 64; ++j) nl[j] = NL[j * 64]; }
    float B = ab.y, A = ab.x;
#pragma unroll
    for (int o = 1; o < 64; o <<= 1) { const float Bp = __shfl_up(B, o), Ap = __shfl_up(A, o); if (lane >= o) { A = fmaxf(Ap + B, A); B = Bp + B; } }
    const float mc = fmaxf(B, A);
    float mp = __shfl_up(mc, 1); if (lane == 0) mp = 0.f;
    const float fCv = __builtin_amdgcn_exp2f((ab.y + mp - mc) * LOG2E), fKv = __builtin_amdgcn_exp2f((ab.x - mc) * LOG2E);
    if (NST) MST[lane * 4 + 2] = mp;
    float* NP = (float*)(a.ws + WS_NPREV) + (size_t)bh * 64 * 64 + lane;
    float c0 = 0.f, c1 = 0.f, n0 = 0.f;
#pragma unroll
    for (int j = 0; j < 64; ++j) {
        const float fC = rdlane(fCv, j), fK = rdlane(fKv, j);
        CP[(size_t)j * 4096] = pk2(c0, c1);
        c0 = fC * c0 + fK * bflo(kl[j]); c1 = fC * c1 + fK * bfhi(kl[j]);
        if (NST) { NP[j * 64] = n0; n0 = fC * n0 + fK * nl[j]; }
    }
}
__device__ __forceinline__ void m2_item(const Args& a, int vb) {
    if ((vb & 7) == 0 && __builtin_amdgcn_readfirstlane(threadIdx.x >> 6) == 0) m2_item_t<true>(a, vb); else m2_item_t<false>(a, vb);
}
#ifndef M2_MASK
#define M2_MASK 7
#endif
constexpr int M2_CTR_DONE = 2176;
__device__ __forceinline__ void m2_worker(const Args& a, int nblk, int blk) {
    unsigned n = 0;
    if (nblk == 256) {
        if (((blk >> 3) & M2_MASK) != 0) return;
        constexpr int NWK = 256 / (M2_MASK + 1);
        const int w = ((blk >> 3) / (M2_MASK + 1)) * 8 + (blk & 7);
        for (int vb = w; vb < 256; vb += NWK) { m2_item(a, vb); ++n; }
    } else for (int vb = blk; vb < 256; vb += nblk) { m2_item(a, vb); ++n; }
    asm volatile("s_waitcnt vmcnt(0)" ::: "memory");
    __syncthreads();
    if (threadIdx.x == 0 && n) {
        __builtin_amdgcn_fence(__ATOMIC_RELEASE, "agent");
        asm volatile("s_waitcnt vmcnt(0)" ::: "memory");
        (void)__hip_atomic_fetch_add((unsigned*)(a.ws + WS_CTL) + M2_CTR_DONE, n, __ATOMIC_RELAXED, __HIP_MEMORY_SCOPE_AGENT);
    }
}
__device__ __forceinline__ void m2_wait_all(const Args& a) {
    unsigned* done = (unsigned*)(a.ws + WS_CTL) + M2_CTR_DONE; unsigned sp = 0;
    while (__hip_atomic_load(done, __ATOMIC_RELAXED, __HIP_MEMORY_SCOPE_AGENT) < 256u) { __builtin_amdgcn_s_sleep(2); if (++sp > (1u << 22)) break; }
#ifndef M2_NOACQ
    __builtin_amdgcn_fence(__ATOMIC_ACQUIRE, "agent");
    asm volatile("s_waitcnt vmcnt(0)" ::: "memory");
#endif
}

struct M3Pre { u32x4 qv, kv, vr[2], cp[2]; float gmrow, mprev, bc, gm, u, np; };
__device__ __forceinline__ void m3_load_front(const Args& a, int g, M3Pre& P) {
    const int tid = threadIdx.x; const int bh = g >> 6, c = g & 63, b = bh >> 3, h = bh & 7; const int s0 = c * 64, tok0 = b * SEQ + s0;
    const int prow = tid >> 3, pc = (tid & 7) * 8;
    P.qv = *(const u32x4*)((const bf16*)(a.ws + WS_QC) + ((size_t)bh * SEQ + s0 + prow) * 64 + pc);
    P.kv = *(const u32x4*)((const bf16*)(a.ws + WS_KC) + ((size_t)bh * SEQ + s0 + prow) * 64 + pc);
    const bf16* MV = (const bf16*)(a.ws + WS_SEC + SEC_MV * SEC_BYTES); const bf16* CP = (const bf16*)(a.ws + WS_CPREV) + (size_t)g * 8192;
#pragma unroll
    for (int i = 0; i < 2; ++i) { const int ci = tid + 512 * i, s = ci >> 4, vc = (ci & 15) * 8; P.vr[i] = *(const u32x4*)(MV + (size_t)(tok0 + s) * 1024 + h * 128 + vc);
        P.cp[i] = *(const u32x4*)(CP + (size_t)ci * 8); }
    const float* GV = (const float*)(a.ws + WS_GV) + (size_t)g * 192;
    P.gmrow = GV[64 + prow]; P.mprev = ((const float*)(a.ws + WS_MST))[(size_t)g * 4 + 2];
    if (tid < 64) { P.bc = GV[tid]; P.gm = GV[64 + tid]; P.u = GV[128 + tid]; P.np = ((const float*)(a.ws + WS_NPREV))[(size_t)g * 64 + tid]; }
}
__device__ __forceinline__ void m3_phase(const Args& a, lptr lds, int nblk, int blk) {
    const int tid = threadIdx.x, lane = tid & 63, wid = __builtin_amdgcn_readfirstlane(tid >> 6), r32 = lane & 31, hi = lane >> 5;
    constexpr int QIMG = 16384, KIMG = 25600, SIMG = 34816, QPIMG = 44032, CPIMG = 53248, FARR = 71680, GNOFF = 74240, HIMG = 78336, HP = 132;
    LAS float* fu = (LAS float*)(lds + FARR); LAS float* fMt = fu + 64; LAS float* fwi = fu + 128; LAS float* fmt = fu + 192; LAS float* fnp = fu + 256; LAS float* fqn = fu + 320; LAS float* fdsp = fu + 384;
    LAS float* gn = (LAS float*)(lds + GNOFF); LAS float* himg = (LAS float*)(lds + HIMG); LAS float* fhd = (LAS float*)(lds + 112128 + 64);
    constexpr int NITEM = BATCH * NH * NCHUNK;
    unsigned* ctr = (unsigned*)(a.ws + WS_CTL) + 2048; LAS int* qslot = (LAS int*)(lds + 112128);
    if (tid == 0) { qslot[0] = (int)atomicAdd(ctr, 1u); qslot[1] = (int)atomicAdd(ctr, 1u); m2_wait_all(a); }
    for (int i = tid; i < 1024; i += NTHREADS) gn[i] = a.in[IN_MNW][i];
    __syncthreads();
    int g = __builtin_amdgcn_readfirstlane(qslot[0]), gnext = __builtin_amdgcn_readfirstlane(qslot[1]);
    __syncthreads();
    if (g >= NITEM) return;
    M3Pre P; m3_load_front(a, g, P);
    const int prow = tid >> 3, pc = (tid & 7) * 8, seg = tid & 7; int qpar = 0;
    for (;;) {
        const int bh = g >> 6, c = g & 63, b = bh >> 3, h = bh & 7; const int tok0 = b * SEQ + c * 64;
        if (tid == 0) qslot[qpar] = (int)atomicAdd(ctr, 1u);
        { const float Mtr = fmaxf(P.mprev, P.gmrow), wi = fexp(P.mprev - Mtr);
#pragma unroll
          for (int i = 0; i < 2; ++i) { const int ci = tid + 512 * i, s = ci >> 4, vc = (ci & 15) * 8; *(LAS u32x4*)(lds + t_st(s, vc)) = P.vr[i];
              const int v = ci >> 3, dc = (ci & 7) * 8; *(LAS u32x4*)(lds + CPIMG + v * ROWP + dc * 2) = P.cp[i]; }
          *(LAS u32x4*)(lds + QIMG + prow * ROWP + pc * 2) = P.qv; *(LAS u32x4*)(lds + KIMG + prow * ROWP + pc * 2) = P.kv;
          float f[8]; unpack8(P.qv, f); u32x4 o; o.x = pk2(f[0] * wi, f[1] * wi); o.y = pk2(f[2] * wi, f[3] * wi); o.z = pk2(f[4] * wi, f[5] * wi); o.w = pk2(f[6] * wi, f[7] * wi);
          *(LAS u32x4*)(lds + QPIMG + prow * ROWP + pc * 2) = o;
          if (tid < 64) { const float Mt = fmaxf(P.mprev, P.gm); fu[tid] = P.u; fMt[tid] = Mt; fwi[tid] = fexp(P.mprev - Mt); fmt[tid] = P.bc + Mt; fnp[tid] = P.np; } }
        const bf16* MO = (const bf16*)(a.ws + WS_SEC + SEC_MO * SEC_BYTES) + (size_t)(tok0 + prow) * 1024 + h * 128 + seg * 16;
        const bf16* MZ = (const bf16*)(a.ws + WS_SEC + SEC_MZ * SEC_BYTES) + (size_t)(tok0 + prow) * 1024 + h * 128 + seg * 16;
        const u32x4 mo0 = *(const u32x4*)MO, mo1 = *(const u32x4*)(MO + 8), mz0 = *(const u32x4*)MZ, mz1 = *(const u32x4*)(MZ + 8);
        const bool more = gnext < NITEM;
        M3Pre Pn; m3_load_front(a, more ? gnext : g, Pn);
        __syncthreads();
        if (wid < 4) {
            const int sb = wid & 1, tb = wid >> 1;
            f32x16 acc = {};
            if (sb <= tb) {
#pragma unroll
                for (int k0 = 0; k0 < 4; ++k0) { const bf16x8 Kf = *(const LAS bf16x8*)(lds + KIMG + (sb * 32 + r32) * ROWP + (k0 * 16 + hi * 8) * 2);
                    const bf16x8 Qf = *(const LAS bf16x8*)(lds + QIMG + (tb * 32 + r32) * ROWP + (k0 * 16 + hi * 8) * 2);
                    acc = __builtin_amdgcn_mfma_f32_32x32x16_bf16(Kf, Qf, acc, 0, 0, 0); }
            }
            const int t = tb * 32 + r32; const float Mt = fMt[t]; float rsum = 0.f;
#pragma unroll
            for (int gq = 0; gq < 4; ++gq) { float v[4];
#pragma unroll
                for (int e = 0; e < 4; ++e) { const int s = sb * 32 + 8 * gq + 4 * hi + e; const float d = fexp(fu[s] - Mt); v[e] = (s <= t) ? acc[4 * gq + e] * d : 0.f; rsum += v[e]; }
                v2u o; o.x = pk2(v[0], v[1]); o.y = pk2(v[2], v[3]);
                *(LAS v2u*)(lds + SIMG + t * ROWP + (sb * 32 + 8 * gq + 4 * hi) * 2) = o; }
            fdsp[t * 4 + sb * 2 + hi] = rsum;
        } else {
            const int tq = tid - 256, row = tq >> 2, part = tq & 3;
            const u32x4 q0 = *(const LAS u32x4*)(lds + QIMG + row * ROWP + part * 32), q1 = *(const LAS u32x4*)(lds + QIMG + row * ROWP + part * 32 + 16);
            float f[16]; unpack8(q0, f); unpack8(q1, f + 8); float s = 0.f;
#pragma unroll
            for (int e = 0; e < 16; ++e) s += f[e] * fnp[part * 16 + e];
            s += __shfl_xor(s, 1); s += __shfl_xor(s, 2);
            if (part == 0) fqn[row] = s;
        }
        __syncthreads();
        if (tid < 64) {
            const int t = tid; const float den = ((fdsp[t * 4 + 0] + fdsp[t * 4 + 1]) + (fdsp[t * 4 + 2] + fdsp[t * 4 + 3])) + fwi[t] * fqn[t];
            fhd[t] = __builtin_amdgcn_rcpf(fmaxf(fabsf(den), fexp(-fmt[t]))); }
        {
            const int tb = wid >> 2, vb = wid & 3;
            f32x16 acc = {};
            const int va = (int)(uintptr_t)lds + t_rd_base(lane) + vb * 512;
            bf16x8 Af, Bf;
#define M3_STEP(ks) do { Af = *(const LAS bf16x8*)(lds + SIMG + (tb * 32 + r32) * ROWP + ((ks) * 16 + hi * 8) * 2); TRFRAG(Bf, va, ks); acc = __builtin_amdgcn_mfma_f32_32x32x16_bf16(Af, Bf, acc, 0, 0, 0); } while (0)
            M3_STEP(0); M3_STEP(1); M3_STEP(2); M3_STEP(3);
#undef M3_STEP
#pragma unroll
            for (int k0 = 0; k0 < 4; ++k0) { const bf16x8 Aq = *(const LAS bf16x8*)(lds + QPIMG + (tb * 32 + r32) * ROWP + (k0 * 16 + hi * 8) * 2);
                const bf16x8 Cf = *(const LAS bf16x8*)(lds + CPIMG + (vb * 32 + r32) * ROWP + (k0 * 16 + hi * 8) * 2);
                acc = __builtin_amdgcn_mfma_f32_32x32x16_bf16(Aq, Cf, acc, 0, 0, 0); }
#pragma unroll
            for (int r = 0; r < 16; ++r) himg[(tb * 32 + crow(r, hi)) * HP + vb * 32 + r32] = acc[r];
        }
        __syncthreads();
        {
            float hv[16], of[16], zf[16];
#pragma unroll
            for (int j = 0; j < 4; ++j) { const pg8::f32x4 x = *(const LAS pg8::f32x4*)(himg + prow * HP + seg * 16 + 4 * j); hv[4 * j] = x[0]; hv[4 * j + 1] = x[1]; hv[4 * j + 2] = x[2]; hv[4 * j + 3] = x[3]; }
            unpack8(mo0, of); unpack8(mo1, of + 8); unpack8(mz0, zf); unpack8(mz1, zf + 8);
            float ss = 0.f; const float hdr = fhd[prow];
#pragma unroll
            for (int e = 0; e < 16; ++e) { hv[e] *= hdr * fsigmoid(of[e]); ss += hv[e] * hv[e]; }
            ss += __shfl_xor(ss, 1); ss += __shfl_xor(ss, 2); ss += __shfl_xor(ss, 4);
            const float rs = 1.0f / sqrtf(ss * (1.f / 128.f) + NORM_EPS);
            float y[16];
#pragma unroll
            for (int e = 0; e < 16; ++e) y[e] = hv[e] * rs * gn[h * 128 + seg * 16 + e] * (zf[e] * fsigmoid(zf[e]));
            u32x4 o0, o1; o0.x = pk2(y[0], y[1]); o0.y = pk2(y[2], y[3]); o0.z = pk2(y[4], y[5]); o0.w = pk2(y[6], y[7]);
            o1.x = pk2(y[8], y[9]); o1.y = pk2(y[10], y[11]); o1.z = pk2(y[12], y[13]); o1.w = pk2(y[14], y[15]);
            bf16* Y = (bf16*)(a.ws + WS_Y) + (size_t)(tok0 + prow) * 2048 + 1024 + h * 128 + seg * 16;
            *(u32x4*)Y = o0; *(u32x4*)(Y + 8) = o1;
        }
        if (!more) break;
        g = gnext; P = Pn; gnext = __builtin_amdgcn_readfirstlane(qslot[qpar]); qpar ^= 1;
    }
    __syncthreads();
}
#undef TRFRAG
}

#define XB_TMO      128
#define XB_XCNT(j)  (256  + 64 * (j))
#define XB_XSUB(j)  (1280 + 64 * (j))
#define XB_XGEN(j)  (2304 + 64 * (j))
#define XB_TOP      3328
#define XB_TOPGEN   3392
#define XCD_BAR_WORDS 3456
#define XB_SPIN_CAP (1u << 18)

__device__ __forceinline__ unsigned xb_ld(unsigned* p)              { return __hip_atomic_load(p, __ATOMIC_RELAXED, __HIP_MEMORY_SCOPE_AGENT); }
__device__ __forceinline__ unsigned xb_add(unsigned* p, unsigned v) { return __hip_atomic_fetch_add(p, v, __ATOMIC_RELAXED, __HIP_MEMORY_SCOPE_AGENT); }
__device__ __forceinline__ unsigned xb_xcc_id() { return (unsigned)__builtin_amdgcn_s_getreg((3 << 11) | 20) & 0xFu; }
#define XB_SPIN(cond, bar) do { unsigned _sp = 0; while (cond) { __builtin_amdgcn_s_sleep(1); \
    if ((++_sp & 255u) == 0u) { if (xb_ld(&(bar)[XB_TMO])) break; if (_sp > XB_SPIN_CAP) { atomicAdd(&(bar)[XB_TMO], 1u); break; } } } } while (0)

struct XcdBarrier {
    unsigned* bar; unsigned x;
    volatile LAS unsigned* st;
};

__device__ __forceinline__ XcdBarrier xcd_barrier_post(unsigned* bar, volatile LAS unsigned* st) {
    XcdBarrier b; b.bar = bar; b.x = xb_xcc_id(); b.st = st;
    if (threadIdx.x == 0) (void)xb_add(&bar[XB_XCNT(b.x)], 1u);
    return b;
}
__device__ __forceinline__ void xcd_barrier_complete(unsigned* bar, unsigned x, unsigned& nloc, unsigned& nx) {
    const unsigned G = gridDim.x * gridDim.y * gridDim.z;
    unsigned sum, cnt, mine, sp = 0u;
    for (;;) {
        sum = 0u; cnt = 0u; mine = 0u;
#pragma unroll
        for (unsigned j = 0; j < 16; ++j) { const unsigned c = xb_ld(&bar[XB_XCNT(j)]); sum += c; cnt += (c > 0u) ? 1u : 0u; mine = (j == x) ? c : mine; }
        if (sum == G) break;
        __builtin_amdgcn_s_sleep(1);
        if ((++sp & 255u) == 0u) { if (xb_ld(&bar[XB_TMO])) break; if (sp > XB_SPIN_CAP) { atomicAdd(&bar[XB_TMO], 1u); break; } }
    }
    nloc = mine > 0u ? mine : 1u; nx = cnt > 0u ? cnt : 1u;
}

__device__ __forceinline__ void xcd_barrier(const XcdBarrier& b) {
    asm volatile("s_waitcnt vmcnt(0)" ::: "memory");
    __syncthreads();
    if (threadIdx.x == 0) {
        unsigned* bar = b.bar;
        __builtin_amdgcn_s_waitcnt(0);
        unsigned nloc = b.st[0], nx = b.st[1];
        if (nloc == 0u) { xcd_barrier_complete(bar, b.x, nloc, nx); b.st[0] = nloc; b.st[1] = nx; }
        const unsigned old = xb_add(&bar[XB_XSUB(b.x)], 1u);
        const unsigned gen = old / nloc;
        if (old + 1u == (gen + 1u) * nloc) {
            __builtin_amdgcn_fence(__ATOMIC_RELEASE, "agent");
            asm volatile("s_waitcnt vmcnt(0)" ::: "memory");
            const unsigned og = xb_add(&bar[XB_TOP], 1u);
            const unsigned tg = og / nx;
            if (og + 1u == (tg + 1u) * nx) xb_add(&bar[XB_TOPGEN], 1u);
            else XB_SPIN(xb_ld(&bar[XB_TOPGEN]) == tg, bar);
            __builtin_amdgcn_fence(__ATOMIC_ACQUIRE, "agent");
            xb_add(&bar[XB_XGEN(b.x)], 1u);
            asm volatile("s_waitcnt vmcnt(0)" ::: "memory");
        } else {
            XB_SPIN(xb_ld(&bar[XB_XGEN(b.x)]) == gen, bar);
            __builtin_amdgcn_fence(__ATOMIC_ACQUIRE, "agent");
            asm volatile("s_waitcnt vmcnt(0)" ::: "memory");
        }
    }
    __syncthreads();
}

constexpr int N_PHASES = 7;
__global__ void __launch_bounds__(NTHREADS, 2) mega_fwd(Args a) {
    extern __shared__ __attribute__((aligned(16))) unsigned char lds_raw[];
    LAS unsigned char* lds = (LAS unsigned char*)lds_raw;
    const int blk = blockIdx.x, nblk = gridDim.x;
    const int lo = a.ph_lo, hi = a.ph_hi;
    volatile LAS unsigned* MISC = (volatile LAS unsigned*)(lds + LDS_BYTES - 64);
    if (threadIdx.x < 16) MISC[threadIdx.x] = 0u;
    __syncthreads();
    XcdBarrier bar = xcd_barrier_post((unsigned*)(a.ws + WS_CTL) + 4096, MISC + 8);
#ifndef PROBE_REPEAT
#define PROBE_REPEAT -1
#endif
#ifndef PROBE_FLAGS
#define PROBE_FLAGS 0
#endif
#define REP(k)
#define IN(k) (lo <= (k) && (k) < hi)
#define SEAM(k) do { if (IN(k) && IN((k) + 1)) xcd_barrier(bar); } while (0)
    if (IN(0)) { REP(0) phase_prep(a, lds, nblk, blk); }
    SEAM(0);
    if (IN(1)) REP(1) {
        for (int c = blk; c < M_TOK / 64; c += nblk) gate_unit(a, lds, c);
        pg8::Gemm g{(const pg8::bf16_t*)(a.ws + WS_XN), (const pg8::bf16_t*)(a.ws + WS_WIN), M_TOK, NMAIN, DM};
        pg8::EpiProj E{a.ws + WS_SEC, QSCALE};
        if (nblk == 256) { pg8::XcdColOrder S; S.init(M_TOK, NMAIN, nblk, blk); pg8::gemm_phase<pg8::EpiProj, pg8::XcdColOrder, true, true>(lds, g, S, E); }
        else { pg8::StaticOrder S; S.init(M_TOK, NMAIN, nblk, blk); pg8::gemm_phase<pg8::EpiProj, pg8::StaticOrder, true, true>(lds, g, S, E); }
    }
    SEAM(1);
    if (IN(2)) {
        for (int it = blk; it < BATCH * NH * 8; it += nblk) fox_cumsum_item(a, lds, it);
        fox::knorm_pass(a, nblk, blk);
        ml::m1_phase(a, (ml::lptr)lds, nblk, blk);
    }
    SEAM(2);
    if (IN(4)) {
        ml::m2_worker(a, nblk, blk);
        REP(4) fox::phase(a, (fox::lptr)lds, nblk, blk);
        REP(41) ml::m3_phase(a, (ml::lptr)lds, nblk, blk);
    }
    SEAM(4);
    if (IN(5)) REP(5) {
        pg8::Gemm g{(const pg8::bf16_t*)(a.ws + WS_Y), (const pg8::bf16_t*)(a.ws + WS_WOUT), M_TOK, DM, DM};
        pg8::StaticOrder S; S.init(M_TOK, DM, nblk, blk);
        pg8::EpiOut E{(pg8::bf16_t*)(a.ws + WS_DELTA)};
        pg8::gemm_phase<pg8::EpiOut, pg8::StaticOrder, true, true>(lds, g, S, E);
    }
    SEAM(5);
    if (IN(6)) { REP(6) phase_final(a, nblk, blk); }
#undef IN
#undef SEAM
}

#ifndef MK_N_LAUNCHES
#define MK_N_LAUNCHES 1
#endif
extern "C" void kernel_launch(void* const* d_in, const int* in_sizes, int n_in, void* d_out, int out_size, void* d_ws, size_t ws_size, hipStream_t stream) {
    static int grid = 0;
    if (grid == 0) {
        if (n_in != 12 || in_sizes[0] != M_TOK * DM || in_sizes[2] != DM * IN_COLS || out_size != M_TOK * DM || ws_size < WS_END) {
            fprintf(stderr, "kernel_launch: shape mismatch n_in %d in0 %d in2 %d out %d ws %zu\n", n_in, n_in > 0 ? in_sizes[0] : -1, n_in > 2 ? in_sizes[2] : -1, out_size, ws_size); grid = -1; return; }
        int dev = 0, cus = 0, per_cu = 0;
        if (hipGetDevice(&dev) != hipSuccess || hipDeviceGetAttribute(&cus, hipDeviceAttributeMultiprocessorCount, dev) != hipSuccess) { grid = -1; return; }
        if (hipFuncSetAttribute((const void*)mega_fwd, hipFuncAttributeMaxDynamicSharedMemorySize, LDS_BYTES) != hipSuccess) { fprintf(stderr, "kernel_launch: hipFuncSetAttribute failed\n"); grid = -1; return; }
        if (hipOccupancyMaxActiveBlocksPerMultiprocessor(&per_cu, (const void*)mega_fwd, NTHREADS, LDS_BYTES) != hipSuccess || per_cu < 1) { fprintf(stderr, "kernel_launch: occupancy query says %d blocks per CU\n", per_cu); per_cu = 1; }
        (void)hipGetLastError();
        grid = cus;
    }
    if (grid < 0) return;
    Args a{};
    for (int i = 0; i < 12; ++i) a.in[i] = (const float*)d_in[i];
    a.out = (float*)d_out; a.ws = (unsigned char*)d_ws;
    if (hipMemsetAsync((char*)d_ws + WS_CTL, 0, 65536, stream) != hipSuccess) { fprintf(stderr, "kernel_launch: hipMemsetAsync failed\n"); return; }
    if (MK_N_LAUNCHES == 1) {
        a.ph_lo = 0; a.ph_hi = N_PHASES;
        void* args[] = {&a};
        hipError_t e = hipLaunchCooperativeKernel((const void*)mega_fwd, dim3(grid), dim3(NTHREADS), args, LDS_BYTES, stream);
        if (e != hipSuccess) fprintf(stderr, "kernel_launch: cooperative launch failed: %s (grid %d)\n", hipGetErrorString(e), grid);
    } else {
        for (int p = 0; p < N_PHASES; ++p) { a.ph_lo = p; a.ph_hi = p + 1; for (int r = 0; r < (p == PROBE_REPEAT ? 2 : 1); ++r) { a.flags = r ? PROBE_FLAGS : 0; hipLaunchKernelGGL(mega_fwd, dim3(grid), dim3(NTHREADS), LDS_BYTES, stream, a); } }
        if (PROBE_REPEAT == 56) for (int p = 5; p < 7; ++p) { a.ph_lo = p; a.ph_hi = p + 1; hipLaunchKernelGGL(mega_fwd, dim3(grid), dim3(NTHREADS), LDS_BYTES, stream, a); }
    }
}
```

Measured before the change: 932.5 us.

## Interleave workspace layouts, restructure gate and cumsum, overlap final prefetch with barrier

Result: faster. 864.7 us (-7.3%).

```diff
diff --git a/kernel.hip b/kernel.hip
--- a/kernel.hip
+++ b/kernel.hip
@@ -35,6 +35,9 @@
 constexpr size_t WS_CPREV = 448 * MiB;
 constexpr size_t WS_END = 480 * MiB;
 enum { SEC_FQ = 0, SEC_FK, SEC_FV, SEC_FZ, SEC_MQK, SEC_MV, SEC_MO, SEC_MZ };
+__host__ __device__ __forceinline__ constexpr unsigned hm_off(unsigned s, unsigned d) { return (s >> 1) * 256u + (d >> 5) * 64u + (s & 1u) * 32u + (d & 31u); }
+__host__ __device__ __forceinline__ constexpr unsigned tm_off(unsigned row, unsigned c) { return (row >> 1) * 2048u + (c >> 5) * 64u + (row & 1u) * 32u + (c & 31u); }
+__host__ __device__ __forceinline__ constexpr unsigned dm_off(unsigned row, unsigned c) { return (row >> 1) * 4096u + (c >> 5) * 64u + (row & 1u) * 32u + (c & 31u); }
 
 typedef unsigned short bf16;
 typedef unsigned v4u __attribute__((ext_vector_type(4)));
@@ -83,7 +86,7 @@
 typedef short bf16x8 __attribute__((ext_vector_type(8)));
 typedef float f32x4 __attribute__((ext_vector_type(4)));
 typedef unsigned u32x4 __attribute__((ext_vector_type(4)));
-constexpr int BM = 256, BK = 64, HALF = 128, HTB = HALF * BK * 2  , STAGE_BYTES = 8 * HTB, NXCD = 8, WGM = 4;
+constexpr int BM = 256, BK = 64, HALF = 128, HTB = HALF * BK * 2  , STAGE_BYTES = 8 * HTB, NXCD = 8, WGM = 8;
 
 __host__ __device__ __forceinline__ int lds_byte(int r, int c) { const int st = (r >> 4) * 2 + (c >> 5), rr = r & 15, cc = c & 31, ob = rr * 64 + cc * 2; return st * 1024 + (ob ^ (((ob >> 9) & 1) << 5)); }
 __host__ __device__ __forceinline__ void stage_rc(int b, int& R, int& C) { const int st = b / 1024, sb = b % 1024, swz = sb ^ (((sb >> 9) & 1) << 5); R = (st >> 1) * 16 + swz / 64; C = (st & 1) * 32 + (swz % 64) / 2; }
@@ -126,36 +129,32 @@
         const int row0 = u.pm * BM + wr * 64 + fr;
         bf16_t* base = (bf16_t*)(secbase + (size_t)sec * (32u << 20));
         const float sc = sec == 0 ? qscale : 1.f;
-        size_t rstride, bjstride, off0;
-        if (sec < 3) {
-            const int b = row0 >> 12, s0 = row0 & 4095;
-            rstride = 128; bjstride = (size_t)4096 * 128; off0 = ((size_t)(b * 8 + t4 * 2) * 4096 + s0) * 128 + wc * 32 + 8 * fq;
-        } else {
-            rstride = 1024; bjstride = 128; off0 = (size_t)row0 * 1024 + t4 * 256 + wc * 32 + 8 * fq;
-        }
 #pragma unroll
         for (int ai = 0; ai < 2; ++ai)
 #pragma unroll
-            for (int m = 0; m < 4; ++m) { bf16_t* rowp = base + off0 + (size_t)(ai * HALF + m * 16) * rstride;
+            for (int m = 0; m < 4; ++m) { const int row = row0 + ai * HALF + m * 16;
 #pragma unroll
                 for (int bj = 0; bj < 2; ++bj) { f32x4 v0 = acc[ai][bj][m][0] * sc, v1 = acc[ai][bj][m][1] * sc;
                     u32x4 w; w.x = cvt_pk_bf16(v0[0], v0[1]); w.y = cvt_pk_bf16(v0[2], v0[3]); w.z = cvt_pk_bf16(v1[0], v1[1]); w.w = cvt_pk_bf16(v1[2], v1[3]);
-                    __builtin_nontemporal_store(w, (u32x4*)(rowp + bj * bjstride)); } }
+                    size_t off;
+                    if (sec < 3) off = (size_t)((row >> 12) * 8 + t4 * 2 + bj) * (4096u * 128u) + hm_off((unsigned)(row & 4095), (unsigned)(wc * 32 + 8 * fq));
+                    else         off = tm_off((unsigned)row, (unsigned)(t4 * 256 + bj * 128 + wc * 32 + 8 * fq));
+                    __builtin_nontemporal_store(w, (u32x4*)(base + off)); } }
     }
 };
 struct EpiOut {
     static constexpr bool PERM = true, AFTER_DRAIN = false;
     bf16_t* delta;
     __device__ __forceinline__ void operator()(const f32x4 (&acc)[2][2][4][2], const Unit& u, int wr, int wc, int fr, int fq) const {
-        const int row0 = u.pm * BM + wr * 64 + fr; bf16_t* base = delta + (size_t)row0 * 2048 + u.pn * BM + wc * 32 + 8 * fq;
+        const int row0 = u.pm * BM + wr * 64 + fr;
 #pragma unroll
         for (int ai = 0; ai < 2; ++ai)
 #pragma unroll
-            for (int m = 0; m < 4; ++m) { bf16_t* rowp = base + (size_t)(ai * HALF + m * 16) * 2048;
+            for (int m = 0; m < 4; ++m) { const int row = row0 + ai * HALF + m * 16;
 #pragma unroll
                 for (int bj = 0; bj < 2; ++bj) { const f32x4 v0 = acc[ai][bj][m][0], v1 = acc[ai][bj][m][1];
                     u32x4 w; w.x = cvt_pk_bf16(v0[0], v0[1]); w.y = cvt_pk_bf16(v0[2], v0[3]); w.z = cvt_pk_bf16(v1[0], v1[1]); w.w = cvt_pk_bf16(v1[2], v1[3]);
-                    *(u32x4*)(rowp + bj * HALF) = w; } }
+                    *(u32x4*)(delta + dm_off((unsigned)row, (unsigned)(u.pn * BM + bj * HALF + wc * 32 + 8 * fq))) = w; } }
     }
 };
 
@@ -297,64 +296,79 @@
 }
 struct XRow { pg8::f32x4 v[8]; };
 __device__ __forceinline__ void xrow_load(XRow& R, const float* x, int m, int lane) {
-    const pg8::f32x4* xr = (const pg8::f32x4*)(x + (size_t)m * DM) + 2 * lane;
-#pragma unroll
-    for (int j = 0; j < 4; ++j) { R.v[2 * j] = xr[128 * j]; R.v[2 * j + 1] = xr[128 * j + 1]; }
+    const pg8::f32x4* xr = (const pg8::f32x4*)(x + (size_t)m * DM) + lane;
+#pragma unroll
+    for (int j = 0; j < 8; ++j) R.v[j] = __builtin_nontemporal_load(xr + 64 * j);
 }
 __device__ __forceinline__ void xrow_store(const XRow& R, const pg8::f32x4 (&g)[8], bf16* XN, int m, int lane) {
     float s = 0.f;
 #pragma unroll
     for (int j = 0; j < 8; ++j) s += (R.v[j][0] * R.v[j][0] + R.v[j][1] * R.v[j][1]) + (R.v[j][2] * R.v[j][2] + R.v[j][3] * R.v[j][3]);
     const float rstd = 1.0f / sqrtf(wave_sum(s) * (1.f / DM) + NORM_EPS);
-    v4u* o = (v4u*)(XN + (size_t)m * DM) + lane;
-#pragma unroll
-    for (int j = 0; j < 4; ++j) { const pg8::f32x4 a0 = R.v[2 * j] * rstd * g[2 * j], a1 = R.v[2 * j + 1] * rstd * g[2 * j + 1];
-        v4u w; w.x = pk2(a0[0], a0[1]); w.y = pk2(a0[2], a0[3]); w.z = pk2(a1[0], a1[1]); w.w = pk2(a1[2], a1[3]); o[64 * j] = w; }
+    const bool odd = lane & 1;
+    v4u* o = (v4u*)(XN + (size_t)m * DM) + (odd ? 32 : 0) + (lane >> 1);
+#pragma unroll
+    for (int jj = 0; jj < 4; ++jj) { const pg8::f32x4 a0 = R.v[2 * jj] * rstd * g[2 * jj], a1 = R.v[2 * jj + 1] * rstd * g[2 * jj + 1];
+        const unsigned p0x = pk2(a0[0], a0[1]), p0y = pk2(a0[2], a0[3]), p1x = pk2(a1[0], a1[1]), p1y = pk2(a1[2], a1[3]);
+        const unsigned rx = (unsigned)__shfl_xor((int)(odd ? p0x : p1x), 1), ry = (unsigned)__shfl_xor((int)(odd ? p0y : p1y), 1);
+        v4u w; w.x = odd ? rx : p0x; w.y = odd ? ry : p0y; w.z = odd ? p1x : rx; w.w = odd ? p1y : ry; o[64 * jj] = w; }
 }
 struct TTile { const float* src; bf16* dst; int ldw; };
 __device__ __forceinline__ void ttile_load(const TTile& t, pg8::f32x4 (&r)[8], int wave, int lane) {
 #pragma unroll
     for (int i = 0; i < 8; ++i) r[i] = *(const pg8::f32x4*)(t.src + (size_t)(8 * i + wave) * t.ldw + 4 * lane);
+}
+constexpr int T_MAIN = 32 * 32, T_OUT = 32 * 8, NTILES = T_MAIN + T_OUT;
+__device__ __forceinline__ void transpose_tiles(const Args& a, LAS unsigned char* lds, int first, int step, int end) {
+    const int tid = threadIdx.x, lane = tid & 63, wave = tid >> 6;
+    const float* win = a.in[IN_WIN]; const float* wout = a.in[IN_WOUT];
+    bf16* WIN_T = (bf16*)(a.ws + WS_WIN); bf16* WOUT_T = (bf16*)(a.ws + WS_WOUT);
+    constexpr int TP = 260;
+    LAS float* tile = (LAS float*)lds;
+#define P0_DECODE(it_, T_) do { int r_ = (it_); if (r_ < T_MAIN) { const int kb = r_ >> 5, n0 = 256 * (r_ & 31); T_.src = win + (size_t)(64 * kb) * IN_COLS + (n0 < 4096 ? n0 : n0 + 8); T_.dst = WIN_T + (size_t)n0 * DM + 64 * kb; T_.ldw = IN_COLS; } \
+        else { r_ -= T_MAIN; const int kb = r_ >> 3, n0 = 256 * (r_ & 7); T_.src = wout + (size_t)(64 * kb) * DM + n0; T_.dst = WOUT_T + (size_t)n0 * DM + 64 * kb; T_.ldw = DM; } } while (0)
+    TTile T; pg8::f32x4 r[8];
+    int it = first; if (it < end) { P0_DECODE(it, T); ttile_load(T, r, wave, lane); }
+    for (; it < end; it += step) {
+#pragma unroll
+        for (int i = 0; i < 8; ++i) { const int k = 8 * i + wave; *(LAS pg8::f32x4*)(tile + k * TP + ((4 * lane + 4 * i) & 255)) = r[i]; }
+        bf16* dst = T.dst;
+        const int itn = it + step; { const int itc = itn < end ? itn : it; P0_DECODE(itc, T); ttile_load(T, r, wave, lane); } __builtin_amdgcn_sched_barrier(0);
+        __syncthreads();
+        const int c = lane & 7;
+#pragma unroll
+        for (int j = 0; j < 4; ++j) { const int n = 32 * wave + 8 * j + (lane >> 3); const LAS float* s = tile + (8 * c) * TP + ((n + 4 * c) & 255);
+            v4u o; o.x = pk2(s[0 * TP], s[1 * TP]); o.y = pk2(s[2 * TP], s[3 * TP]); o.z = pk2(s[4 * TP], s[5 * TP]); o.w = pk2(s[6 * TP], s[7 * TP]);
+            *(v4u*)(dst + (size_t)n * DM + 8 * c) = o; }
+        __syncthreads();
+    }
+#undef P0_DECODE
 }
 __device__ __forceinline__ void phase_prep(const Args& a, LAS unsigned char* lds, int nblk, int blk) {
     const int tid = threadIdx.x, lane = tid & 63, wave = tid >> 6;
     const int gw = blk * NWAVES + wave, NGW = nblk * NWAVES;
-    const float* win = a.in[IN_WIN]; const float* wout = a.in[IN_WOUT];
-    bf16* WIN_T = (bf16*)(a.ws + WS_WIN); bf16* WG_T = (bf16*)(a.ws + WS_WGT); bf16* WOUT_T = (bf16*)(a.ws + WS_WOUT);
-    constexpr int T_MAIN = 32 * 32, T_OUT = 32 * 8, NTILES = T_MAIN + T_OUT, TP = 260;
-    LAS float* tile = (LAS float*)lds;
-#define P0_DECODE(it_, T_) do { int r_ = (it_); if (r_ < T_MAIN) { const int kb = r_ >> 5, n0 = 256 * (r_ & 31); T_.src = win + (size_t)(64 * kb) * IN_COLS + (n0 < 4096 ? n0 : n0 + 8); T_.dst = WIN_T + (size_t)n0 * DM + 64 * kb; T_.ldw = IN_COLS; } \
-        else { r_ -= T_MAIN; const int kb = r_ >> 3, n0 = 256 * (r_ & 7); T_.src = wout + (size_t)(64 * kb) * DM + n0; T_.dst = WOUT_T + (size_t)n0 * DM + 64 * kb; T_.ldw = DM; } } while (0)
+    const float* win = a.in[IN_WIN]; bf16* WG_T = (bf16*)(a.ws + WS_WGT);
     if (!(a.flags & 1)) {
-        TTile T; pg8::f32x4 r[8];
-        int it = blk; if (it < NTILES) { P0_DECODE(it, T); ttile_load(T, r, wave, lane); }
-        for (; it < NTILES; it += nblk) {
-#pragma unroll
-            for (int i = 0; i < 8; ++i) { const int k = 8 * i + wave; *(LAS pg8::f32x4*)(tile + k * TP + ((4 * lane + 4 * i) & 255)) = r[i]; }
-            const bf16* dummy = nullptr; (void)dummy;
-            bf16* dst = T.dst;
-            const int itn = it + nblk; { const int itc = itn < NTILES ? itn : it; P0_DECODE(itc, T); ttile_load(T, r, wave, lane); } __builtin_amdgcn_sched_barrier(0);
-            __syncthreads();
-            const int c = lane & 7;
-#pragma unroll
-            for (int j = 0; j < 4; ++j) { const int n = 32 * wave + 8 * j + (lane >> 3); const LAS float* s = tile + (8 * c) * TP + ((n + 4 * c) & 255);
-                v4u o; o.x = pk2(s[0 * TP], s[1 * TP]); o.y = pk2(s[2 * TP], s[3 * TP]); o.z = pk2(s[4 * TP], s[5 * TP]); o.w = pk2(s[6 * TP], s[7 * TP]);
-                *(v4u*)(dst + (size_t)n * DM + 8 * c) = o; }
-            __syncthreads();
-        }
+        transpose_tiles(a, lds, blk, nblk, T_MAIN);
         if (gw < 32) p0_transpose_gate(win, IN_COLS, 64 * gw, WG_T, DM, (LAS float*)(lds + wave * 16384), lane);
         __syncthreads();
     }
-#undef P0_DECODE
     const float* x = a.in[IN_X]; bf16* XN = (bf16*)(a.ws + WS_XN);
     pg8::f32x4 g[8];
-    { const pg8::f32x4* wr = (const pg8::f32x4*)a.in[IN_NORMW] + 2 * lane;
-#pragma unroll
-      for (int j = 0; j < 4; ++j) { g[2 * j] = wr[128 * j]; g[2 * j + 1] = wr[128 * j + 1]; } }
+    { const pg8::f32x4* wr = (const pg8::f32x4*)a.in[IN_NORMW] + lane;
+#pragma unroll
+      for (int j = 0; j < 8; ++j) g[j] = wr[64 * j]; }
     XRow R0, R1, R2, R3;
     int m = (a.flags & 2) ? M_TOK : gw;
 #define XLD(R_, m_) do { xrow_load(R_, x, (m_) < M_TOK ? (m_) : M_TOK - 1, lane); __builtin_amdgcn_sched_barrier(0); } while (0)
 #define XST(R_, m_) do { if ((m_) < M_TOK) xrow_store(R_, g, XN, (m_), lane); __builtin_amdgcn_sched_barrier(0); } while (0)
+    if (NGW * 8 == M_TOK && !(a.flags & 2)) {
+#define XK(k_) (gw + (k_) * NGW)
+        XLD(R0, XK(0)); XLD(R1, XK(1)); XLD(R2, XK(2));
+        XLD(R3, XK(3)); XST(R0, XK(0)); XLD(R0, XK(4)); XST(R1, XK(1)); XLD(R1, XK(5)); XST(R2, XK(2)); XLD(R2, XK(6)); XST(R3, XK(3));
+        XLD(R3, XK(7)); XST(R0, XK(4)); XST(R1, XK(5)); XST(R2, XK(6)); XST(R3, XK(7));
+#undef XK
+    } else {
     XLD(R0, m); XLD(R1, m + NGW); XLD(R2, m + 2 * NGW);
     for (; m < M_TOK; m += 4 * NGW) {
         XLD(R3, m + 3 * NGW); XST(R0, m);
@@ -362,6 +376,7 @@
         XLD(R1, m + 5 * NGW); XST(R2, m + 2 * NGW);
         XLD(R2, m + 6 * NGW); XST(R3, m + 3 * NGW);
     }
+    }
 #undef XLD
 #undef XST
 }
@@ -370,80 +385,116 @@
     const int tid = threadIdx.x, lane = tid & 63, wave = tid >> 6, r32 = lane & 31, hi = lane >> 5;
     const bf16* XN = (const bf16*)(a.ws + WS_XN); const bf16* WG_T = (const bf16*)(a.ws + WS_WGT);
     f32x16 acc0 = {}, acc1 = {};
-    const bf16* a0 = XN + (size_t)(64 * c + r32) * DM + 256 * wave + 8 * hi; const bf16* a1 = a0 + (size_t)32 * DM;
-    const bf16* bp = WG_T + (size_t)r32 * DM + 256 * wave + 8 * hi;
-#pragma unroll 8
-    for (int ks = 0; ks < 16; ++ks) {
-        const pg8::bf16x8 A0 = *(const pg8::bf16x8*)(a0 + 16 * ks), A1 = *(const pg8::bf16x8*)(a1 + 16 * ks), Bf = *(const pg8::bf16x8*)(bp + 16 * ks);
-        acc0 = __builtin_amdgcn_mfma_f32_32x32x16_bf16(A0, Bf, acc0, 0, 0, 0);
-        acc1 = __builtin_amdgcn_mfma_f32_32x32x16_bf16(A1, Bf, acc1, 0, 0, 0);
-    }
+    constexpr int GP = 144;
+    LAS unsigned char* img = lds + wave * (96 * GP); LAS unsigned char* imgb = img + 64 * GP;
+    const bf16* ag = XN + (size_t)(64 * c + (lane >> 3)) * DM + 256 * wave + 8 * (lane & 7);
+    const bf16* bg = WG_T + (size_t)(lane >> 3) * DM + 256 * wave + 8 * (lane & 7);
+    pg8::u32x4 sa[4][8], sb[4][4];
+#pragma unroll
+    for (int q = 0; q < 4; ++q) {
+#pragma unroll
+        for (int i = 0; i < 8; ++i) sa[q][i] = *(const pg8::u32x4*)(ag + (size_t)(8 * i) * DM + 64 * q);
+#pragma unroll
+        for (int i = 0; i < 4; ++i) sb[q][i] = *(const pg8::u32x4*)(bg + (size_t)(8 * i) * DM + 64 * q); }
+#pragma unroll
+    for (int q = 0; q < 4; ++q) {
+#pragma unroll
+        for (int i = 0; i < 8; ++i) *(LAS pg8::u32x4*)(img + (8 * i + (lane >> 3)) * GP + (lane & 7) * 16) = sa[q][i];
+#pragma unroll
+        for (int i = 0; i < 4; ++i) *(LAS pg8::u32x4*)(imgb + (8 * i + (lane >> 3)) * GP + (lane & 7) * 16) = sb[q][i];
+#pragma unroll
+        for (int ks = 0; ks < 4; ++ks) {
+            const pg8::bf16x8 A0 = *(const LAS pg8::bf16x8*)(img + r32 * GP + (16 * ks + 8 * hi) * 2), A1 = *(const LAS pg8::bf16x8*)(img + (32 + r32) * GP + (16 * ks + 8 * hi) * 2);
+            const pg8::bf16x8 Bf = *(const LAS pg8::bf16x8*)(imgb + r32 * GP + (16 * ks + 8 * hi) * 2);
+            acc0 = __builtin_amdgcn_mfma_f32_32x32x16_bf16(A0, Bf, acc0, 0, 0, 0);
+            acc1 = __builtin_amdgcn_mfma_f32_32x32x16_bf16(A1, Bf, acc1, 0, 0, 0);
+        }
+    }
+    __syncthreads();
     LAS float* part = (LAS float*)lds;
 #pragma unroll
     for (int r = 0; r < 16; ++r) { const int row = (r & 3) + 8 * (r >> 2) + 4 * hi;
         part[(wave * 64 + row) * 32 + r32] = acc0[r]; part[(wave * 64 + 32 + row) * 32 + r32] = acc1[r]; }
     __syncthreads();
     float* G = (float*)(a.ws + WS_GATE);
+    float csum = 0.f;
     for (int e = tid; e < 64 * 32; e += NTHREADS) { const int row = e >> 5, j = e & 31; float s = 0.f;
 #pragma unroll
         for (int w = 0; w < 8; ++w) s += part[(w * 64 + row) * 32 + j];
         float v;
         if (j < 8) v = logsigmoidf(s + a.in[IN_FOXFB][j]); else if (j < 16) v = s + a.in[IN_MIB][j - 8]; else if (j < 24) v = logsigmoidf(s + a.in[IN_MFB][j - 16]); else v = 0.f;
-        G[(size_t)(64 * c + row) * 32 + j] = v; }
-    __syncthreads();
-}
-
-__device__ __forceinline__ void fox_cumsum_item(const Args& a, LAS unsigned char* lds, int it) {
-    const int tid = threadIdx.x, lane = tid & 63, wave = tid >> 6; const int bh = it >> 3, part = it & 7, b = bh >> 3, h = bh & 7;
-    const float* G = (const float*)(a.ws + WS_GATE) + (size_t)b * SEQ * 32 + h; bf16* KB = (bf16*)(a.ws + WS_KBIAS);
-    LAS float* wtot = (LAS float*)lds;
-    const int s = part * 512 + tid;
-    const float v = G[(size_t)s * 32];
-    float pre = 0.f;
-    for (int j = 0; j < part; ++j) pre += G[(size_t)(j * 512 + tid) * 32];
-    const float incl = wave_scan_add(v);
-    pre = wave_sum(pre);
-    if (lane == 63) wtot[wave] = incl;
-    if (lane == 0) wtot[8 + wave] = pre;
-    __syncthreads();
-    float base = 0.f;
-#pragma unroll
-    for (int w = 0; w < 8; ++w) { base += wtot[8 + w]; if (w < wave) base += wtot[w]; }
+        G[(size_t)(64 * c + row) * 32 + j] = v; csum += v; }
+    csum += __shfl_xor(csum, 32);
+    LAS float* cpart = (LAS float*)(lds + 65536);
+    if (lane < 32) cpart[wave * 32 + lane] = csum;
+    __syncthreads();
+    if (tid < 32) { float s = 0.f;
+#pragma unroll
+        for (int w = 0; w < 8; ++w) s += cpart[w * 32 + tid];
+        ((float*)(a.ws + WS_ROWSS))[(size_t)c * 32 + tid] = s; }
+    __syncthreads();
+}
+
+__device__ __forceinline__ void fox_cumsum_item(const Args& a, int it) {
+    const int tid = threadIdx.x, lane = tid & 63, h = tid >> 6; const int b = it >> 6, jb = it & 63, bh = b * 8 + h, s = jb * 64 + lane;
+    const float v = ((const float*)(a.ws + WS_GATE))[((size_t)b * SEQ + s) * 32 + h];
+    const float bs = lane < jb ? ((const float*)(a.ws + WS_ROWSS))[(size_t)(b * 64 + lane) * 32 + h] : 0.f;
+    const float incl = wave_scan_add(v), base = wave_sum(bs);
     const float kb2 = -(base + incl) * LOG2E;
     const unsigned h1 = f2bf(kb2); const float r1 = kb2 - bf2f(h1); const unsigned h2 = f2bf(r1); const float r2 = r1 - bf2f(h2); const unsigned h3 = f2bf(r2);
     v4u o; o.x = h1 | (h2 << 16); o.y = h3; o.z = 0u; o.w = 0u;
-    *(v4u*)(KB + ((size_t)bh * SEQ + s) * 8) = o;
-    if ((s & 63) == 63) ((float*)(a.ws + WS_KBND))[bh * 64 + (s >> 6)] = kb2 + 0.01f;
-    __syncthreads();
+    *(v4u*)((bf16*)(a.ws + WS_KBIAS) + ((size_t)bh * SEQ + s) * 8) = o;
+    if (lane == 63) ((float*)(a.ws + WS_KBND))[bh * 64 + jb] = kb2 + 0.01f;
 }
 
 struct ORow { pg8::f32x4 v[8]; v4u d[4]; };
-__device__ __forceinline__ void orow_load(ORow& R, const float* x, const bf16* delta, int m, int lane) {
-    const pg8::f32x4* xr = (const pg8::f32x4*)(x + (size_t)m * DM) + 2 * lane; const v4u* dr = (const v4u*)(delta + (size_t)m * DM) + lane;
-#pragma unroll
-    for (int j = 0; j < 4; ++j) { R.v[2 * j] = xr[128 * j]; R.v[2 * j + 1] = xr[128 * j + 1]; R.d[j] = dr[64 * j]; }
-}
+__device__ __forceinline__ void orow_load_x(ORow& R, const float* x, int m, int lane) {
+    const pg8::f32x4* xr = (const pg8::f32x4*)(x + (size_t)m * DM) + lane;
+#pragma unroll
+    for (int j = 0; j < 8; ++j) R.v[j] = __builtin_nontemporal_load(xr + 64 * j);
+}
+__device__ __forceinline__ void orow_load_d(ORow& R, const bf16* delta, int m, int lane) {
+    const int p0 = ((lane & 1) ? 32 : 0) + (lane >> 1);
+    const v4u* dr = (const v4u*)delta + (size_t)(m >> 1) * 512 + (m & 1) * 4 + (p0 >> 2) * 8 + (p0 & 3);
+#pragma unroll
+    for (int jj = 0; jj < 4; ++jj) R.d[jj] = dr[128 * jj];
+}
+__device__ __forceinline__ void orow_load(ORow& R, const float* x, const bf16* delta, int m, int lane) { orow_load_x(R, x, m, lane); orow_load_d(R, delta, m, lane); }
 __device__ __forceinline__ void orow_store(ORow& R, const pg8::f32x4 (&g)[8], float* out, int m, int lane) {
-    float s = 0.f;
-#pragma unroll
-    for (int j = 0; j < 4; ++j) { const v4u d = R.d[j];
-        R.v[2 * j] += (pg8::f32x4){bflo(d.x), bfhi(d.x), bflo(d.y), bfhi(d.y)}; R.v[2 * j + 1] += (pg8::f32x4){bflo(d.z), bfhi(d.z), bflo(d.w), bfhi(d.w)};
-        const pg8::f32x4 a0 = R.v[2 * j], a1 = R.v[2 * j + 1];
+    float s = 0.f; const bool odd = lane & 1;
+#pragma unroll
+    for (int jj = 0; jj < 4; ++jj) { const v4u d = R.d[jj];
+        const unsigned rx = (unsigned)__shfl_xor((int)(odd ? d.x : d.z), 1), ry = (unsigned)__shfl_xor((int)(odd ? d.y : d.w), 1);
+        const unsigned e0x = odd ? rx : d.x, e0y = odd ? ry : d.y, e1x = odd ? d.z : rx, e1y = odd ? d.w : ry;
+        R.v[2 * jj] += (pg8::f32x4){bflo(e0x), bfhi(e0x), bflo(e0y), bfhi(e0y)}; R.v[2 * jj + 1] += (pg8::f32x4){bflo(e1x), bfhi(e1x), bflo(e1y), bfhi(e1y)};
+        const pg8::f32x4 a0 = R.v[2 * jj], a1 = R.v[2 * jj + 1];
         s += ((a0[0] * a0[0] + a0[1] * a0[1]) + (a0[2] * a0[2] + a0[3] * a0[3])) + ((a1[0] * a1[0] + a1[1] * a1[1]) + (a1[2] * a1[2] + a1[3] * a1[3])); }
     const float rstd = 1.0f / sqrtf(wave_sum(s) * (1.f / DM) + NORM_EPS);
-    pg8::f32x4* o = (pg8::f32x4*)(out + (size_t)m * DM) + 2 * lane;
-#pragma unroll
-    for (int j = 0; j < 4; ++j) { o[128 * j] = R.v[2 * j] * rstd * g[2 * j]; o[128 * j + 1] = R.v[2 * j + 1] * rstd * g[2 * j + 1]; }
-}
-__device__ __forceinline__ void phase_final(const Args& a, int nblk, int blk) {
+    pg8::f32x4* o = (pg8::f32x4*)(out + (size_t)m * DM) + lane;
+#pragma unroll
+    for (int j = 0; j < 8; ++j) o[64 * j] = R.v[j] * rstd * g[j];
+}
+__device__ __forceinline__ void final_prefetch(const Args& a, int nblk, int blk, ORow& RA, pg8::f32x4 (&g)[8]) {
+    const int tid = threadIdx.x, lane = tid & 63, wave = tid >> 6; const int gw = blk * NWAVES + wave;
+    { const pg8::f32x4* wr = (const pg8::f32x4*)a.in[IN_FINW] + lane;
+#pragma unroll
+      for (int j = 0; j < 8; ++j) g[j] = wr[64 * j]; }
+    orow_load_x(RA, a.in[IN_X], gw < M_TOK ? gw : M_TOK - 1, lane);
+}
+__device__ __forceinline__ void phase_final(const Args& a, int nblk, int blk, ORow& RA, const pg8::f32x4 (&g)[8]) {
     const int tid = threadIdx.x, lane = tid & 63, wave = tid >> 6; const int gw = blk * NWAVES + wave, NGW = nblk * NWAVES;
     const bf16* delta = (const bf16*)(a.ws + WS_DELTA); const float* x = a.in[IN_X];
-    pg8::f32x4 g[8];
-    { const pg8::f32x4* wr = (const pg8::f32x4*)a.in[IN_FINW] + 2 * lane;
-#pragma unroll
-      for (int j = 0; j < 4; ++j) { g[2 * j] = wr[128 * j]; g[2 * j + 1] = wr[128 * j + 1]; } }
-    ORow RA, RB;
-    int m = gw; orow_load(RA, x, delta, m < M_TOK ? m : M_TOK - 1, lane);
+    ORow RB;
+    if (NGW * 8 == M_TOK) {
+#define OL(R_, k_) do { orow_load(R_, x, delta, gw + (k_) * NGW, lane); __builtin_amdgcn_sched_barrier(0); } while (0)
+#define OS(R_, k_) do { orow_store(R_, g, a.out, gw + (k_) * NGW, lane); __builtin_amdgcn_sched_barrier(0); } while (0)
+        orow_load_d(RA, delta, gw, lane); __builtin_amdgcn_sched_barrier(0);
+        OL(RB, 1); OS(RA, 0); OL(RA, 2); OS(RB, 1); OL(RB, 3); OS(RA, 2); OL(RA, 4); OS(RB, 3); OL(RB, 5); OS(RA, 4); OL(RA, 6); OS(RB, 5); OL(RB, 7); OS(RA, 6); OS(RB, 7);
+#undef OL
+#undef OS
+        return;
+    }
+    int m = gw; orow_load_d(RA, delta, m < M_TOK ? m : M_TOK - 1, lane);
     for (; m < M_TOK; m += 2 * NGW) {
         const int mb = m + NGW, mc = m + 2 * NGW;
         orow_load(RB, x, delta, mb < M_TOK ? mb : M_TOK - 1, lane); __builtin_amdgcn_sched_barrier(0);
@@ -514,24 +565,31 @@
     PK4(p0, 0, pa0); PK4(p0, 8, pa1); PK4(p1, 0, pa2); PK4(p1, 8, pa3);
 #undef PK4
 }
+template <int N> __device__ __forceinline__ void lgkm_wait(bf16x8& f) { asm volatile("s_waitcnt lgkmcnt(%1)" : "+v"(f) : "i"(N) : "memory"); }
+template <int KB, int I> __device__ __forceinline__ void qkt_rd(bf16x8& f, const int (&ka)[4], int kbb) {
+    if constexpr (I < 16) { constexpr int d0 = I >> 1; asm volatile("ds_read_b128 %0, %1 offset:%2" : "=&v"(f) : "v"(ka[d0 & 3]), "i"(OFF_K + KB * SHM_K + (d0 >> 2) * 128 + (I & 1) * 8192) : "memory"); }
+    else asm volatile("ds_read_b128 %0, %1 offset:%2" : "=&v"(f) : "v"(kbb), "i"(KB * 1024 + (I & 1) * 512) : "memory");
+}
+template <int KB, int I> __device__ __forceinline__ void qkt_step(f32x16& p0, f32x16& p1, bf16x8 (&f)[4], const int (&ka)[4], int kbb, const bf16x8* qr, bf16x8 qone) {
+    constexpr int last = I + 3 < 17 ? I + 3 : 17;
+    lgkm_wait<last - I>(f[I & 3]);
+    const bf16x8 qb = I < 16 ? qr[I >> 1] : qone;
+    if constexpr (I & 1) p1 = __builtin_amdgcn_mfma_f32_32x32x16_bf16(f[I & 3], qb, p1, 0, 0, 0);
+    else                 p0 = __builtin_amdgcn_mfma_f32_32x32x16_bf16(f[I & 3], qb, p0, 0, 0, 0);
+    if constexpr (I + 4 < 18) qkt_rd<KB, I + 4>(f[I & 3], ka, kbb);
+    if constexpr (I + 1 < 18) qkt_step<KB, I + 1>(p0, p1, f, ka, kbb, qr, qone);
+}
 template <int KB>
 __device__ __forceinline__ void qkt(f32x16& p0, f32x16& p1, lptr lds, int r32, int hi, const bf16x8* qr, bf16x8 qone) {
     p0 = f32x16{}; p1 = f32x16{};
     __builtin_amdgcn_s_setprio(1);
-    lptr kb[4];
-#pragma unroll
-    for (int dd = 0; dd < 4; ++dd) kb[dd] = lds + OFF_K + KB * SHM_K + KSWZ(r32, (dd * 16 + hi * 8) * 2);
-#pragma unroll
-    for (int d0 = 0; d0 < 8; ++d0) { lptr a = kb[d0 & 3] + (d0 >> 2) * 128;
-        bf16x8 b0 = *(const LAS bf16x8*)(a);
-        bf16x8 b1 = *(const LAS bf16x8*)(a + 32 * 256);
-        p0 = __builtin_amdgcn_mfma_f32_32x32x16_bf16(b0, qr[d0], p0, 0, 0, 0);
-        p1 = __builtin_amdgcn_mfma_f32_32x32x16_bf16(b1, qr[d0], p1, 0, 0, 0); }
-    { lptr a = lds + OFF_KB + KB * 1024 + r32 * 16;
-        bf16x8 b0 = *(const LAS bf16x8*)(a);
-        bf16x8 b1 = *(const LAS bf16x8*)(a + 512);
-        p0 = __builtin_amdgcn_mfma_f32_32x32x16_bf16(b0, qone, p0, 0, 0, 0);
-        p1 = __builtin_amdgcn_mfma_f32_32x32x16_bf16(b1, qone, p1, 0, 0, 0); }
+    int ka[4];
+#pragma unroll
+    for (int dd = 0; dd < 4; ++dd) ka[dd] = (int)(uintptr_t)lds + KSWZ(r32, (dd * 16 + hi * 8) * 2);
+    const int kbb = (int)(uintptr_t)lds + OFF_KB + r32 * 16;
+    bf16x8 f[4];
+    qkt_rd<KB, 0>(f[0], ka, kbb); qkt_rd<KB, 1>(f[1], ka, kbb); qkt_rd<KB, 2>(f[2], ka, kbb); qkt_rd<KB, 3>(f[3], ka, kbb);
+    qkt_step<KB, 0>(p0, p1, f, ka, kbb, qr, qone);
     __builtin_amdgcn_s_setprio(0);
 }
 template <int VB>
@@ -564,7 +622,7 @@
     return __builtin_amdgcn_make_buffer_rsrc((void*)(((unsigned long long)hi << 32) | lo), 0, bytes, 0x00020000);
 }
 struct EpiParams { const float* g; const bf16* FZ; bf16* Y; };
-__device__ __forceinline__ void block(const BlockRef& cur, lptr lds, const EpiParams& E, unsigned* ctr, int blk, LAS int* slot) {
+template <int ORD> __device__ __forceinline__ void block(const BlockRef& cur, lptr lds, const EpiParams& E, unsigned* ctr, int blk, LAS int* slot) {
     Seam S;
     const int tid = threadIdx.x, wid = __builtin_amdgcn_readfirstlane(tid >> 6), lane = tid & 63, r32 = lane & 31, hi = lane >> 5;
     const int NT = (cur.P0 + QB) / KVBLK;
@@ -576,16 +634,17 @@
     const int sr = tid >> 4, sc = (tid & 15) * 8, vst0 = v_st(sr, sc), vst1 = v_st(32 + sr, sc), kws = KSWZ(sr, sc * 2);
     const int vb0 = (int)(uintptr_t)(lds) + v_rd_base(lane);
     const __amdgpu_buffer_rsrc_t rsK = mk_rsrc(cur.K, SEQ * 256), rsV = mk_rsrc(cur.V, SEQ * 256), rsB = mk_rsrc(cur.KB, SEQ * 16), rsQ = mk_rsrc(cur.Q, QB * 256);
-    const int voffKV = (sr * D + sc) * 2;
+    const int voffKV = (int)hm_off((unsigned)sr, (unsigned)sc) * 2;
     bf16x8 qone; { u32x4 w = {hi ? 0u : 0x3F803F80u, hi ? 0u : 0x00003F80u, 0u, 0u}; qone = __builtin_bit_cast(bf16x8, w); }
 #define RESC(a) do { if (__any((a) < 1.f)) { if (hi == 0) al_l[r32] = (a); asm volatile("s_waitcnt lgkmcnt(0)" ::: "memory");              \
                      _Pragma("unroll") for (int d_ = 0; d_ < 4; ++d_) _Pragma("unroll") for (int r = 0; r < 16; ++r) o[d_][r] *= al_l[crow(r, hi)]; } } while (0)
 #define KBASE(t) ((NT - 1 - (t)) * KVBLK)
 #define MASKT(P0_, P1_, t) do { const int kb_ = KBASE(t); if (kb_ + KVBLK - 1 > qlo) mask_tile(P0_, P1_, qm - kb_); } while (0)
     f32x16 pA0, pA1, pB0, pB1; float mnA, mnB, alA, alB; bf16x8 pa0, pa1, pa2, pa3;
-    { const int voffQ = ((wid * QBLK + r32) * D + hi * 8) * 2;
-#pragma unroll
-      for (int d0 = 0; d0 < 8; ++d0) S.qr[d0] = BL128(rsQ, voffQ, d0 * 32); }
+    { const int voffQ = (int)hm_off((unsigned)(wid * QBLK + r32), (unsigned)(hi * 8)) * 2;
+#pragma unroll
+      for (int d0 = 0; d0 < 8; ++d0) S.qr[d0] = BL128(rsQ, voffQ, (d0 >> 1) * 128 + (d0 & 1) * 32); }
+    SLOAD_H(KBASE(0)); SBAR();
     float qn;
     { float ssq = 0.f;
 #pragma unroll
@@ -593,7 +652,7 @@
           ssq += (bflo(w.x) * bflo(w.x) + bfhi(w.x) * bfhi(w.x)) + (bflo(w.y) * bflo(w.y) + bfhi(w.y) * bfhi(w.y)) + (bflo(w.z) * bflo(w.z) + bfhi(w.z) * bfhi(w.z)) + (bflo(w.w) * bflo(w.w) + bfhi(w.w) * bfhi(w.w)); }
       auto rr = __builtin_amdgcn_permlane32_swap(__float_as_uint(ssq), __float_as_uint(ssq), false, false);
       qn = sqrtf(__uint_as_float(rr[0]) + __uint_as_float(rr[1])) * 1.001f; }
-    SLOAD_H(KBASE(0)); VMW(); SWRITE_HK(0);
+    VMW(); SWRITE_HK(0);
     __syncthreads();
     SWRITE_HV(0); SBAR();
     SLOAD_H(KBASE(1));
@@ -601,20 +660,35 @@
     MASKT(pA0, pA1, 0); partialSM(pA0, pA1, m_reg, mnA, alA);
     VMW(); SWRITE_H(1);
     __syncthreads();
-#define HALF_STEP(PX0, PX1, mnX, alX, PY0, PY1, alY, t, KB, VB, SB, VOTE) do {                                                      \
-        SBAR(); qkt<KB>(PX0, PX1, lds, r32, hi, S.qr, qone);                                             \
-        finishSM(PY0, PY1, alY, l_reg, pa0, pa1, pa2, pa3); SBAR();                                                           \
-        if ((t) + 1 < NTe) { SLOAD_H(KBASE((t) + 1)); SBAR(); }                                               \
-        pv_tile<VB>(o, vb0, pa0, pa1, pa2, pa3); MASKT(PX0, PX1, (t)); partialSM(PX0, PX1, m_reg, mnX, alX);                                        \
+#define HALF_TAIL(alX, t, SB, VOTE)                                                                                           \
         const int jj_ = NT - 1 - ((t) + 2);                                                                                   \
         if (VOTE && jj_ >= 0) { const bool sk_ = __all(qn * cur.ksuf[jj_] + cur.kbnd[jj_] - m_reg < -152.f); if (lane == 0) vote[wid] = sk_ ? 1 : 0; }                      \
         __syncthreads();                                                                                                      \
         if ((t) + 1 < NTe) { VMW(); SWRITE_H(SB); }                                                                          \
         if (VOTE && jj_ >= 0) { const int v_ = vote[lane & 7]; if (__all(v_ != 0)) NTe = (t) + 2; }                                          \
-        RESC(alX); __syncthreads(); } while (0)
-    for (int t = 1; t + 1 < NTe; t += 2) {
-        HALF_STEP(pB0, pB1, mnB, alB, pA0, pA1, alA, t, 1, 0, 0, false);
-        HALF_STEP(pA0, pA1, mnA, alA, pB0, pB1, alB, t + 1, 0, 1, 1, true);
+        RESC(alX); __syncthreads();
+#define HALF_STEP_A(PX0, PX1, mnX, alX, PY0, PY1, alY, t, KB, VB, SB, VOTE) do {                                                    \
+        SBAR(); qkt<KB>(PX0, PX1, lds, r32, hi, S.qr, qone); SBAR();                                                          \
+        finishSM(PY0, PY1, alY, l_reg, pa0, pa1, pa2, pa3); SBAR();                                                           \
+        if ((t) + 1 < NTe) { SLOAD_H(KBASE((t) + 1)); SBAR(); }                                               \
+        pv_tile<VB>(o, vb0, pa0, pa1, pa2, pa3); SBAR(); MASKT(PX0, PX1, (t)); partialSM(PX0, PX1, m_reg, mnX, alX);           \
+        HALF_TAIL(alX, t, SB, VOTE) } while (0)
+#define HALF_STEP_B(PX0, PX1, mnX, alX, PY0, PY1, alY, t, KB, VB, SB, VOTE) do {                                                    \
+        SBAR(); finishSM(PY0, PY1, alY, l_reg, pa0, pa1, pa2, pa3); SBAR();                                                   \
+        qkt<KB>(PX0, PX1, lds, r32, hi, S.qr, qone); SBAR();                                                                  \
+        if ((t) + 1 < NTe) { SLOAD_H(KBASE((t) + 1)); SBAR(); }                                               \
+        MASKT(PX0, PX1, (t)); partialSM(PX0, PX1, m_reg, mnX, alX); SBAR(); pv_tile<VB>(o, vb0, pa0, pa1, pa2, pa3);           \
+        HALF_TAIL(alX, t, SB, VOTE) } while (0)
+    if constexpr (ORD == 0) {
+        for (int t = 1; t + 1 < NTe; t += 2) {
+            HALF_STEP_A(pB0, pB1, mnB, alB, pA0, pA1, alA, t, 1, 0, 0, false);
+            HALF_STEP_A(pA0, pA1, mnA, alA, pB0, pB1, alB, t + 1, 0, 1, 1, true);
+        }
+    } else {
+        for (int t = 1; t + 1 < NTe; t += 2) {
+            HALF_STEP_B(pB0, pB1, mnB, alB, pA0, pA1, alA, t, 1, 0, 0, false);
+            HALF_STEP_B(pA0, pA1, mnA, alA, pB0, pB1, alB, t + 1, 0, 1, 1, true);
+        }
     }
     SBAR(); qkt<1>(pB0, pB1, lds, r32, hi, S.qr, qone); SBAR();
     finishSM(pA0, pA1, alA, l_reg, pa0, pa1, pa2, pa3); SBAR();
@@ -630,16 +704,16 @@
         LAS float* stg = (LAS float*)(lds + OFF_K) + wid * 1024;
         int lane_o = lane; asm volatile("" : "+v"(lane_o));
         const int erow = lane_o >> 3, seg = lane_o & 7;
-        const float* gp = E.g + cur.h * 128 + seg * 16;
+        const float* gp = E.g + cur.h * 128 + seg * 8;
         pg8::f32x4 g4[4];
 #pragma unroll
-        for (int j = 0; j < 4; ++j) g4[j] = *(const pg8::f32x4*)(gp + 4 * j);
+        for (int j = 0; j < 4; ++j) g4[j] = *(const pg8::f32x4*)(gp + (j >> 1) * 64 + (j & 1) * 4);
         const unsigned trow = (unsigned)(cur.tok0 + wid * QBLK);
 #pragma unroll
         for (int p = 0; p < 4; ++p) {
             const unsigned tokr = trow + 8u * p + (unsigned)erow;
-            const bf16* zp = E.FZ + (tokr * 1024u + (unsigned)(cur.h * 128 + seg * 16));
-            const u32x4 z0 = *(const u32x4*)zp, z1 = *(const u32x4*)(zp + 8);
+            const bf16* zp = E.FZ + tm_off(tokr, (unsigned)(cur.h * 128 + seg * 8));
+            const u32x4 z0 = __builtin_nontemporal_load((const u32x4*)zp), z1 = __builtin_nontemporal_load((const u32x4*)(zp + 128));
 #pragma unroll
             for (int rr = 0; rr < 4; ++rr) { const int r = 4 * p + rr; const float rl = __builtin_amdgcn_rcpf(li_l[crow(r, hi)]);
 #pragma unroll
@@ -647,7 +721,7 @@
             asm volatile("s_waitcnt lgkmcnt(0)" ::: "memory");
             float x[16]; float ss = 0.f;
 #pragma unroll
-            for (int j = 0; j < 4; ++j) { const pg8::f32x4 v = *(const LAS pg8::f32x4*)(stg + erow * 128 + seg * 16 + 4 * j); x[4 * j] = v[0]; x[4 * j + 1] = v[1]; x[4 * j + 2] = v[2]; x[4 * j + 3] = v[3];
+            for (int j = 0; j < 4; ++j) { const pg8::f32x4 v = *(const LAS pg8::f32x4*)(stg + erow * 128 + seg * 8 + (j >> 1) * 64 + (j & 1) * 4); x[4 * j] = v[0]; x[4 * j + 1] = v[1]; x[4 * j + 2] = v[2]; x[4 * j + 3] = v[3];
                 ss += (v[0] * v[0] + v[1] * v[1]) + (v[2] * v[2] + v[3] * v[3]); }
             asm volatile("s_waitcnt lgkmcnt(0)" ::: "memory");
             ss += __shfl_xor(ss, 1); ss += __shfl_xor(ss, 2); ss += __shfl_xor(ss, 4);
@@ -659,8 +733,8 @@
             for (int e = 0; e < 16; ++e) y[e] = x[e] * rs * g4[e >> 2][e & 3] * (zf[e] * __builtin_amdgcn_rcpf(1.f + __builtin_amdgcn_exp2f(-zf[e] * LOG2E)));
             u32x4 o0, o1; o0.x = cvtpk(y[0], y[1]); o0.y = cvtpk(y[2], y[3]); o0.z = cvtpk(y[4], y[5]); o0.w = cvtpk(y[6], y[7]);
             o1.x = cvtpk(y[8], y[9]); o1.y = cvtpk(y[10], y[11]); o1.z = cvtpk(y[12], y[13]); o1.w = cvtpk(y[14], y[15]);
-            bf16* yp = E.Y + (tokr * 2048u + (unsigned)(cur.h * 128 + seg * 16));
-            *(u32x4*)yp = o0; *(u32x4*)(yp + 8) = o1;
+            bf16* yp = E.Y + (tokr * 2048u + (unsigned)(cur.h * 128 + seg * 8));
+            *(u32x4*)yp = o0; *(u32x4*)(yp + 64) = o1;
         }
     }
     __syncthreads();
@@ -705,7 +779,7 @@
         const int q = item >> 6, i = item & 63, qb = 15 - (i >> 2), sl = i & 3;
         const int h = (((q & 1) ? 0x7421 : 0x6530) >> (4 * sl)) & 0xF, bh = (q >> 1) * 8 + h;
         const BlockRef cur = make_ref(a, lds, bh, qb);
-        block(cur, lds, E, ctr, blk, slot);
+        if (__builtin_amdgcn_readfirstlane(threadIdx.x >> 6) < 4) block<0>(cur, lds, E, ctr, blk, slot); else block<1>(cur, lds, E, ctr, blk, slot);
     }
     __syncthreads();
 }
@@ -716,14 +790,14 @@
         const u32x4* kr = (const u32x4*)(FK + (size_t)it * 64 * 128) + lane;
         u32x4 w[16];
 #pragma unroll
-        for (int c = 0; c < 16; ++c) w[c] = kr[64 * c];
+        for (int c = 0; c < 16; ++c) w[c] = __builtin_nontemporal_load(kr + 64 * c);
         float mx = 0.f;
 #pragma unroll
         for (int c = 0; c < 16; ++c) { const u32x4 v = w[c];
             float ss = (bflo(v.x) * bflo(v.x) + bfhi(v.x) * bfhi(v.x)) + (bflo(v.y) * bflo(v.y) + bfhi(v.y) * bfhi(v.y)) + (bflo(v.z) * bflo(v.z) + bfhi(v.z) * bfhi(v.z)) + (bflo(v.w) * bflo(v.w) + bfhi(v.w) * bfhi(v.w));
-            ss += __shfl_xor(ss, 1); ss += __shfl_xor(ss, 2); ss += __shfl_xor(ss, 4); ss += __shfl_xor(ss, 8);
+            ss += __shfl_xor(ss, 1); ss += __shfl_xor(ss, 2); ss += __shfl_xor(ss, 8); ss += __shfl_xor(ss, 16);
             mx = fmaxf(mx, ss); }
-        mx = fmaxf(mx, __shfl_xor(mx, 16)); mx = fmaxf(mx, __shfl_xor(mx, 32));
+        mx = fmaxf(mx, __shfl_xor(mx, 4)); mx = fmaxf(mx, __shfl_xor(mx, 32));
         if (lane == 0) KN[it] = sqrtf(mx) * 1.001f;
     }
 }
@@ -754,10 +828,10 @@
     const int cgp = tid & 15, trow = tid >> 4, tA = 2 * trow; const int ch = (cgp >= 8 ? 512 : 0) + h * 64 + (cgp & 7) * 8;
     const bf16* MQK = (const bf16*)(a.ws + WS_SEC + SEC_MQK * SEC_BYTES);
 #pragma unroll
-    for (int j = 0; j < 5; ++j) { const int s = s0 + tA - 3 + j; P.raw[j] = *(const u32x4*)(MQK + (size_t)(tok0 + tA - 3 + j + (s < 0 ? 3 : 0)) * 1024 + ch); }
+    for (int j = 0; j < 5; ++j) { const int s = s0 + tA - 3 + j; P.raw[j] = *(const u32x4*)(MQK + tm_off((unsigned)(tok0 + tA - 3 + j + (s < 0 ? 3 : 0)), (unsigned)ch)); }
     const bf16* MV = (const bf16*)(a.ws + WS_SEC + SEC_MV * SEC_BYTES);
 #pragma unroll
-    for (int i = 0; i < 2; ++i) { const int ci = tid + 512 * i, s = ci >> 4, vc = (ci & 15) * 8; P.vr[i] = *(const u32x4*)(MV + (size_t)(tok0 + s) * 1024 + h * 128 + vc); }
+    for (int i = 0; i < 2; ++i) { const int ci = tid + 512 * i, s = ci >> 4, vc = (ci & 15) * 8; P.vr[i] = __builtin_nontemporal_load((const u32x4*)(MV + tm_off((unsigned)(tok0 + s), (unsigned)(h * 128 + vc)))); }
     const float* cw = a.in[IN_CONVW] + ch; const float* cb = a.in[IN_CONVB] + ch;
 #pragma unroll
     for (int j = 0; j < 4; ++j) { P.cw[2 * j] = *(const pg8::f32x4*)(cw + j * 1024); P.cw[2 * j + 1] = *(const pg8::f32x4*)(cw + j * 1024 + 4); }
@@ -850,7 +924,7 @@
     const float2 ab = *(const float2*)(MST + lane * 4);
     unsigned kl[64]; float nl[NST ? 64 : 1];
 #pragma unroll
-    for (int j = 0; j < 64; ++j) kl[j] = KL[(size_t)j * 4096];
+    for (int j = 0; j < 64; ++j) kl[j] = __builtin_nontemporal_load(KL + (size_t)j * 4096);
     if (NST) { const float* NL = (const float*)(a.ws + WS_NLOC) + (size_t)bh * 64 * 64 + lane;
 #pragma unroll
         for (int j = 0; j < 64; ++j) nl[j] = NL[j * 64]; }
@@ -875,17 +949,17 @@
     if ((vb & 7) == 0 && __builtin_amdgcn_readfirstlane(threadIdx.x >> 6) == 0) m2_item_t<true>(a, vb); else m2_item_t<false>(a, vb);
 }
 #ifndef M2_MASK
-#define M2_MASK 7
+#define M2_MASK 15
 #endif
 constexpr int M2_CTR_DONE = 2176;
-__device__ __forceinline__ void m2_worker(const Args& a, int nblk, int blk) {
+__device__ __forceinline__ bool m2_worker_id(int nblk, int blk, int& w, int& nwk) {
+    if (nblk != 256) { w = blk; nwk = nblk; return true; }
+    w = ((blk >> 3) / (M2_MASK + 1)) * 8 + (blk & 7); nwk = 256 / (M2_MASK + 1);
+    return ((blk >> 3) & M2_MASK) == 0;
+}
+__device__ __forceinline__ void m2_worker(const Args& a, int w, int nwk) {
     unsigned n = 0;
-    if (nblk == 256) {
-        if (((blk >> 3) & M2_MASK) != 0) return;
-        constexpr int NWK = 256 / (M2_MASK + 1);
-        const int w = ((blk >> 3) / (M2_MASK + 1)) * 8 + (blk & 7);
-        for (int vb = w; vb < 256; vb += NWK) { m2_item(a, vb); ++n; }
-    } else for (int vb = blk; vb < 256; vb += nblk) { m2_item(a, vb); ++n; }
+    for (int vb = w; vb < 256; vb += nwk) { m2_item(a, vb); ++n; }
     asm volatile("s_waitcnt vmcnt(0)" ::: "memory");
     __syncthreads();
     if (threadIdx.x == 0 && n) {
@@ -907,12 +981,12 @@
 __device__ __forceinline__ void m3_load_front(const Args& a, int g, M3Pre& P) {
     const int tid = threadIdx.x; const int bh = g >> 6, c = g & 63, b = bh >> 3, h = bh & 7; const int s0 = c * 64, tok0 = b * SEQ + s0;
     const int prow = tid >> 3, pc = (tid & 7) * 8;
-    P.qv = *(const u32x4*)((const bf16*)(a.ws + WS_QC) + ((size_t)bh * SEQ + s0 + prow) * 64 + pc);
-    P.kv = *(const u32x4*)((const bf16*)(a.ws + WS_KC) + ((size_t)bh * SEQ + s0 + prow) * 64 + pc);
+    P.qv = __builtin_nontemporal_load((const u32x4*)((const bf16*)(a.ws + WS_QC) + ((size_t)bh * SEQ + s0 + prow) * 64 + pc));
+    P.kv = __builtin_nontemporal_load((const u32x4*)((const bf16*)(a.ws + WS_KC) + ((size_t)bh * SEQ + s0 + prow) * 64 + pc));
     const bf16* MV = (const bf16*)(a.ws + WS_SEC + SEC_MV * SEC_BYTES); const bf16* CP = (const bf16*)(a.ws + WS_CPREV) + (size_t)g * 8192;
 #pragma unroll
-    for (int i = 0; i < 2; ++i) { const int ci = tid + 512 * i, s = ci >> 4, vc = (ci & 15) * 8; P.vr[i] = *(const u32x4*)(MV + (size_t)(tok0 + s) * 1024 + h * 128 + vc);
-        P.cp[i] = *(const u32x4*)(CP + (size_t)ci * 8); }
+    for (int i = 0; i < 2; ++i) { const int ci = tid + 512 * i, s = ci >> 4, vc = (ci & 15) * 8; P.vr[i] = __builtin_nontemporal_load((const u32x4*)(MV + tm_off((unsigned)(tok0 + s), (unsigned)(h * 128 + vc))));
+        P.cp[i] = __builtin_nontemporal_load((const u32x4*)(CP + (size_t)ci * 8)); }
     const float* GV = (const float*)(a.ws + WS_GV) + (size_t)g * 192;
     P.gmrow = GV[64 + prow]; P.mprev = ((const float*)(a.ws + WS_MST))[(size_t)g * 4 + 2];
     if (tid < 64) { P.bc = GV[tid]; P.gm = GV[64 + tid]; P.u = GV[128 + tid]; P.np = ((const float*)(a.ws + WS_NPREV))[(size_t)g * 64 + tid]; }
@@ -943,9 +1017,9 @@
           float f[8]; unpack8(P.qv, f); u32x4 o; o.x = pk2(f[0] * wi, f[1] * wi); o.y = pk2(f[2] * wi, f[3] * wi); o.z = pk2(f[4] * wi, f[5] * wi); o.w = pk2(f[6] * wi, f[7] * wi);
           *(LAS u32x4*)(lds + QPIMG + prow * ROWP + pc * 2) = o;
           if (tid < 64) { const float Mt = fmaxf(P.mprev, P.gm); fu[tid] = P.u; fMt[tid] = Mt; fwi[tid] = fexp(P.mprev - Mt); fmt[tid] = P.bc + Mt; fnp[tid] = P.np; } }
-        const bf16* MO = (const bf16*)(a.ws + WS_SEC + SEC_MO * SEC_BYTES) + (size_t)(tok0 + prow) * 1024 + h * 128 + seg * 16;
-        const bf16* MZ = (const bf16*)(a.ws + WS_SEC + SEC_MZ * SEC_BYTES) + (size_t)(tok0 + prow) * 1024 + h * 128 + seg * 16;
-        const u32x4 mo0 = *(const u32x4*)MO, mo1 = *(const u32x4*)(MO + 8), mz0 = *(const u32x4*)MZ, mz1 = *(const u32x4*)(MZ + 8);
+        const bf16* MO = (const bf16*)(a.ws + WS_SEC + SEC_MO * SEC_BYTES) + tm_off((unsigned)(tok0 + prow), (unsigned)(h * 128 + seg * 8));
+        const bf16* MZ = (const bf16*)(a.ws + WS_SEC + SEC_MZ * SEC_BYTES) + tm_off((unsigned)(tok0 + prow), (unsigned)(h * 128 + seg * 8));
+        const u32x4 mo0 = __builtin_nontemporal_load((const u32x4*)MO), mo1 = __builtin_nontemporal_load((const u32x4*)(MO + 128)), mz0 = __builtin_nontemporal_load((const u32x4*)MZ), mz1 = __builtin_nontemporal_load((const u32x4*)(MZ + 128));
         const bool more = gnext < NITEM;
         M3Pre Pn; m3_load_front(a, more ? gnext : g, Pn);
         __syncthreads();
@@ -998,7 +1072,7 @@
         {
             float hv[16], of[16], zf[16];
 #pragma unroll
-            for (int j = 0; j < 4; ++j) { const pg8::f32x4 x = *(const LAS pg8::f32x4*)(himg + prow * HP + seg * 16 + 4 * j); hv[4 * j] = x[0]; hv[4 * j + 1] = x[1]; hv[4 * j + 2] = x[2]; hv[4 * j + 3] = x[3]; }
+            for (int j = 0; j < 4; ++j) { const pg8::f32x4 x = *(const LAS pg8::f32x4*)(himg + prow * HP + seg * 8 + (j >> 1) * 64 + (j & 1) * 4); hv[4 * j] = x[0]; hv[4 * j + 1] = x[1]; hv[4 * j + 2] = x[2]; hv[4 * j + 3] = x[3]; }
             unpack8(mo0, of); unpack8(mo1, of + 8); unpack8(mz0, zf); unpack8(mz1, zf + 8);
             float ss = 0.f; const float hdr = fhd[prow];
 #pragma unroll
@@ -1007,11 +1081,11 @@
             const float rs = 1.0f / sqrtf(ss * (1.f / 128.f) + NORM_EPS);
             float y[16];
 #pragma unroll
-            for (int e = 0; e < 16; ++e) y[e] = hv[e] * rs * gn[h * 128 + seg * 16 + e] * (zf[e] * fsigmoid(zf[e]));
+            for (int e = 0; e < 16; ++e) y[e] = hv[e] * rs * gn[h * 128 + seg * 8 + (e >> 3) * 64 + (e & 7)] * (zf[e] * fsigmoid(zf[e]));
             u32x4 o0, o1; o0.x = pk2(y[0], y[1]); o0.y = pk2(y[2], y[3]); o0.z = pk2(y[4], y[5]); o0.w = pk2(y[6], y[7]);
             o1.x = pk2(y[8], y[9]); o1.y = pk2(y[10], y[11]); o1.z = pk2(y[12], y[13]); o1.w = pk2(y[14], y[15]);
-            bf16* Y = (bf16*)(a.ws + WS_Y) + (size_t)(tok0 + prow) * 2048 + 1024 + h * 128 + seg * 16;
-            *(u32x4*)Y = o0; *(u32x4*)(Y + 8) = o1;
+            bf16* Y = (bf16*)(a.ws + WS_Y) + (size_t)(tok0 + prow) * 2048 + 1024 + h * 128 + seg * 8;
+            *(u32x4*)Y = o0; *(u32x4*)(Y + 64) = o1;
         }
         if (!more) break;
         g = gnext; P = Pn; gnext = __builtin_amdgcn_readfirstlane(qslot[qpar]); qpar ^= 1;
@@ -1060,10 +1134,7 @@
     nloc = mine > 0u ? mine : 1u; nx = cnt > 0u ? cnt : 1u;
 }
 
-__device__ __forceinline__ void xcd_barrier(const XcdBarrier& b) {
-    asm volatile("s_waitcnt vmcnt(0)" ::: "memory");
-    __syncthreads();
-    if (threadIdx.x == 0) {
+__device__ __forceinline__ void xcd_barrier_leader(const XcdBarrier& b) {
         unsigned* bar = b.bar;
         __builtin_amdgcn_s_waitcnt(0);
         unsigned nloc = b.st[0], nx = b.st[1];
@@ -1078,14 +1149,17 @@
             if (og + 1u == (tg + 1u) * nx) xb_add(&bar[XB_TOPGEN], 1u);
             else XB_SPIN(xb_ld(&bar[XB_TOPGEN]) == tg, bar);
             __builtin_amdgcn_fence(__ATOMIC_ACQUIRE, "agent");
-            xb_add(&bar[XB_XGEN(b.x)], 1u);
             asm volatile("s_waitcnt vmcnt(0)" ::: "memory");
         } else {
-            XB_SPIN(xb_ld(&bar[XB_XGEN(b.x)]) == gen, bar);
+            XB_SPIN(xb_ld(&bar[XB_TOPGEN]) == gen, bar);
             __builtin_amdgcn_fence(__ATOMIC_ACQUIRE, "agent");
             asm volatile("s_waitcnt vmcnt(0)" ::: "memory");
         }
-    }
+}
+__device__ __forceinline__ void xcd_barrier(const XcdBarrier& b) {
+    asm volatile("s_waitcnt vmcnt(0)" ::: "memory");
+    __syncthreads();
+    if (threadIdx.x == 0) xcd_barrier_leader(b);
     __syncthreads();
 }
 
@@ -1119,13 +1193,13 @@
     }
     SEAM(1);
     if (IN(2)) {
-        for (int it = blk; it < BATCH * NH * 8; it += nblk) fox_cumsum_item(a, lds, it);
+        for (int it = blk; it < BATCH * NCHUNK; it += nblk) fox_cumsum_item(a, it);
         fox::knorm_pass(a, nblk, blk);
         ml::m1_phase(a, (ml::lptr)lds, nblk, blk);
     }
     SEAM(2);
     if (IN(4)) {
-        ml::m2_worker(a, nblk, blk);
+        { int w, nwk; if (ml::m2_worker_id(nblk, blk, w, nwk)) { ml::m2_worker(a, w, nwk); transpose_tiles(a, lds, T_MAIN + w, nwk, NTILES); } }
         REP(4) fox::phase(a, (fox::lptr)lds, nblk, blk);
         REP(41) ml::m3_phase(a, (ml::lptr)lds, nblk, blk);
     }
@@ -1136,8 +1210,19 @@
         pg8::EpiOut E{(pg8::bf16_t*)(a.ws + WS_DELTA)};
         pg8::gemm_phase<pg8::EpiOut, pg8::StaticOrder, true, true>(lds, g, S, E);
     }
-    SEAM(5);
-    if (IN(6)) { REP(6) phase_final(a, nblk, blk); }
+    if (IN(6)) {
+        ORow RA; pg8::f32x4 gfin[8];
+        const bool w0 = __builtin_amdgcn_readfirstlane(threadIdx.x >> 6) == 0;
+        if (IN(5)) {
+            asm volatile("s_waitcnt vmcnt(0)" ::: "memory");
+            __syncthreads();
+            if (!w0) { __builtin_amdgcn_s_sleep(4); final_prefetch(a, nblk, blk, RA, gfin); }
+            if (threadIdx.x == 0) xcd_barrier_leader(bar);
+            __syncthreads();
+            if (w0) final_prefetch(a, nblk, blk, RA, gfin);
+        } else final_prefetch(a, nblk, blk, RA, gfin);
+        REP(6) phase_final(a, nblk, blk, RA, gfin);
+    }
 #undef IN
 #undef SEAM
 }
```
